# Kernel tuning notes

Measured on AMD Instinct MI355X. Metric: run time of the kernel, lower is better.

The kernel has to match this reference:

```python
"""Hybrid bidirectional encoder trunk, DEPTH consecutive layers.

Each layer: sandwich RMSNorm -> ONE combined input projection whose columns are
partitioned among four parallel head groups (A: differential attention, B: multi-head
latent attention, C: GQA with qk-RMSNorm and 2-D axial rotary, D: LongNet dilated
sliding-window attention) -> head-group outputs concatenated -> ONE output projection
-> post RMSNorm -> residual add; then sandwich-normed dense SwiGLU FFN. A T5 relative
position bias table (32 buckets, one column per head of A and D) is shared by all layers.
All mixers are bidirectional.

Inputs: x (BATCH, SEQ, D_MODEL) float32; per-layer weights stacked on a leading DEPTH axis.
Output: (BATCH, SEQ, D_MODEL).
"""
import math
import jax
import jax.numpy as jnp
from jax import lax
import numpy as np

D_MODEL = 2048
BATCH = 1
SEQ = 16384
DEPTH = 4

HEAD_DIM = 128
HEADS_PER_MIXER = D_MODEL // HEAD_DIM // 4
D_MIX = 4 * HEADS_PER_MIXER * HEAD_DIM
Q_BLOCK = 128
GRID_W = 64
NORM_EPS = 1e-6
ROPE_THETA = 10000.0

A_HEADS = HEADS_PER_MIXER
A_HALF = HEAD_DIM // 2
B_HEADS = HEADS_PER_MIXER
B_Q_RANK = 512
B_KV_RANK = 256
B_NOPE = 128
B_ROPE = 64
B_V = HEAD_DIM
C_HEADS = HEADS_PER_MIXER
C_KV_HEADS = C_HEADS // 2
D_HEADS = HEADS_PER_MIXER
D_PATTERNS = ((128, 1), (512, 4), (2048, 16))
D_PAD = max(w // 2 for w, _ in D_PATTERNS)

REL_BUCKETS = 32
REL_MAX_DIST = 1024
REL_HEADS = A_HEADS + D_HEADS

FFN_HIDDEN = -(-(8 * D_MODEL) // (3 * 256)) * 256

A_W = A_HEADS * HEAD_DIM
C_QW = C_HEADS * HEAD_DIM
C_KVW = C_KV_HEADS * HEAD_DIM
D_W = D_HEADS * HEAD_DIM
IN_SIZES = (A_W, A_W, A_W, B_Q_RANK, B_KV_RANK, B_ROPE, C_QW, C_KVW, C_KVW, D_W, D_W, D_W)
IN_COLS = sum(IN_SIZES)
SPLIT_POINTS = tuple(sum(IN_SIZES[:i + 1]) for i in range(len(IN_SIZES) - 1))


def _rmsnorm(x, g):
    xf = x.astype(jnp.float32)
    y = xf * lax.rsqrt(jnp.mean(xf * xf, axis=-1, keepdims=True) + NORM_EPS)
    return (y * g.astype(jnp.float32)).astype(x.dtype)


def _rope_cos_sin(pos, dim):
    inv = ROPE_THETA ** (-jnp.arange(0, dim, 2, dtype=jnp.float32) / dim)
    ang = pos.astype(jnp.float32)[:, None] * inv[None, :]
    return jnp.cos(ang), jnp.sin(ang)


def _apply_rope(x, cos, sin):
    half = x.shape[-1] // 2
    x1 = x[..., :half].astype(jnp.float32)
    x2 = x[..., half:].astype(jnp.float32)
    c = cos[None, :, None, :]
    s = sin[None, :, None, :]
    return jnp.concatenate([x1 * c - x2 * s, x2 * c + x1 * s], axis=-1).astype(x.dtype)


def _axial_rope(x, cos_r, sin_r, cos_c, sin_c):
    half = x.shape[-1] // 2
    return jnp.concatenate([_apply_rope(x[..., :half], cos_r, sin_r),
                            _apply_rope(x[..., half:], cos_c, sin_c)], axis=-1)


def _t5_bucket(rel):
    half = REL_BUCKETS // 2
    max_exact = half // 2
    ret = jnp.where(rel > 0, half, 0)
    n = jnp.abs(rel)
    nf = jnp.maximum(n, max_exact).astype(jnp.float32)
    large = max_exact + (jnp.log(nf / max_exact) / math.log(REL_MAX_DIST / max_exact)
                         * (half - max_exact)).astype(jnp.int32)
    large = jnp.minimum(large, half - 1)
    return ret + jnp.where(n < max_exact, n, large)


def _blocked_attention(q, k, v):
    b, s, hq, dq = q.shape
    hk = k.shape[2]
    g = hq // hk
    nb = s // Q_BLOCK
    scale = dq ** -0.5
    qblocks = jnp.swapaxes(q.reshape(b, nb, Q_BLOCK, hk, g, dq), 0, 1)

    def block(qb):
        logits = jnp.einsum('bqhgd,bkhd->bhgqk', qb, k).astype(jnp.float32) * scale
        p = jax.nn.softmax(logits, axis=-1)
        return jnp.einsum('bhgqk,bkhd->bqhgd', p.astype(v.dtype), v)

    o = lax.map(block, qblocks)
    return jnp.swapaxes(o, 0, 1).reshape(b, s, hq, v.shape[-1])


def _diff_attention(q, k, v, lam, bias_table):
    b, s = q.shape[0], q.shape[1]
    nb = s // Q_BLOCK
    scale = A_HALF ** -0.5
    kpos = jnp.arange(s, dtype=jnp.int32)
    qblocks = jnp.swapaxes(q.reshape(b, nb, Q_BLOCK, A_HEADS, 2, A_HALF), 0, 1)
    starts = jnp.arange(nb, dtype=jnp.int32) * Q_BLOCK

    def block(args):
        qb, start = args
        qpos = start + jnp.arange(Q_BLOCK, dtype=jnp.int32)
        bias = bias_table[_t5_bucket(kpos[None, :] - qpos[:, None])].astype(jnp.float32)
        logits = jnp.einsum('bqhmd,bkhmd->bmhqk', qb, k).astype(jnp.float32) * scale
        logits = logits + jnp.transpose(bias, (2, 0, 1))[None, None]
        p = jax.nn.softmax(logits, axis=-1)
        w = p[:, 0] - lam * p[:, 1]
        return jnp.einsum('bhqk,bkhd->bqhd', w.astype(v.dtype), v)

    o = lax.map(block, (qblocks, starts))
    return jnp.swapaxes(o, 0, 1).reshape(b, s, A_HEADS, HEAD_DIM)


def _dilated_offsets():
    rows = []
    for w, r in D_PATTERNS:
        n = (w // 2) // r
        rows.append(np.arange(-n, n + 1, dtype=np.int32) * r)
    return jnp.asarray(np.stack(rows))


def _dilated_attention(q, k, v, bias_table):
    b, s, h, d = q.shape
    nb = s // Q_BLOCK
    scale = d ** -0.5
    offs = _dilated_offsets()
    bias = jnp.transpose(bias_table[_t5_bucket(offs)], (0, 2, 1)).astype(jnp.float32)
    pad = ((0, 0), (D_PAD, D_PAD), (0, 0), (0, 0))
    kp = jnp.pad(k, pad)
    vp = jnp.pad(v, pad)
    qblocks = jnp.swapaxes(q.reshape(b, nb, Q_BLOCK, h, d), 0, 1)
    starts = jnp.arange(nb, dtype=jnp.int32) * Q_BLOCK

    def block(args):
        qb, start = args
        qpos = start + jnp.arange(Q_BLOCK, dtype=jnp.int32)
        kpos = qpos[:, None, None] + offs[None]
        valid = (kpos >= 0) & (kpos < s)
        kg = kp[:, kpos + D_PAD]
        vg = vp[:, kpos + D_PAD]
        logits = jnp.einsum('bqhd,bqpjhd->bqphj', qb, kg).astype(jnp.float32) * scale + bias[None, None]
        logits = jnp.where(valid[None, :, :, None, :], logits, -jnp.inf)
        lse = jax.nn.logsumexp(logits, axis=-1)
        p = jnp.exp(logits - lse[..., None])
        o = jnp.einsum('bqphj,bqpjhd->bqphd', p.astype(v.dtype), vg)
        alpha = jax.nn.softmax(lse, axis=2)
        return jnp.einsum('bqph,bqphd->bqhd', alpha.astype(v.dtype), o)

    o = lax.map(block, (qblocks, starts))
    return jnp.swapaxes(o, 0, 1).reshape(b, s, h, d)


def setup_inputs(seed: int = 0) -> dict:
    key = jax.random.key(seed)
    ks = jax.random.split(key, 18)
    f32 = jnp.float32

    def nrm(k, shape, scale):
        return jax.random.normal(k, shape, f32) * scale

    def gain(k, shape):
        return 1.0 + 0.02 * jax.random.normal(k, shape, f32)

    return {
        'x': nrm(ks[0], (BATCH, SEQ, D_MODEL), 1.0),
        'rel_bias': nrm(ks[1], (REL_BUCKETS, REL_HEADS), 0.5),
        'norm_mix_pre': gain(ks[2], (DEPTH, D_MODEL)),
        'norm_mix_post': gain(ks[3], (DEPTH, D_MODEL)),
        'norm_ffn_pre': gain(ks[4], (DEPTH, D_MODEL)),
        'norm_ffn_post': gain(ks[5], (DEPTH, D_MODEL)),
        'w_in': nrm(ks[6], (DEPTH, D_MODEL, IN_COLS), D_MODEL ** -0.5),
        'diff_lambda': nrm(ks[7], (DEPTH, 4, A_HALF), 0.1),
        'diff_subln': gain(ks[8], (DEPTH, HEAD_DIM)),
        'mla_q_norm': gain(ks[9], (DEPTH, B_Q_RANK)),
        'mla_kv_norm': gain(ks[10], (DEPTH, B_KV_RANK)),
        'mla_w_uq': nrm(ks[11], (DEPTH, B_Q_RANK, B_HEADS * (B_NOPE + B_ROPE)), B_Q_RANK ** -0.5),
        'mla_w_ukv': nrm(ks[12], (DEPTH, B_KV_RANK, B_HEADS * (B_NOPE + B_V)), B_KV_RANK ** -0.5),
        'gqa_q_norm': gain(ks[13], (DEPTH, HEAD_DIM)),
        'gqa_k_norm': gain(ks[14], (DEPTH, HEAD_DIM)),
        'w_out': nrm(ks[15], (DEPTH, D_MIX, D_MODEL), D_MIX ** -0.5),
        'w_gate_up': nrm(ks[16], (DEPTH, D_MODEL, 2 * FFN_HIDDEN), D_MODEL ** -0.5),
        'w_down': nrm(ks[17], (DEPTH, FFN_HIDDEN, D_MODEL), FFN_HIDDEN ** -0.5),
    }


def reference(x, rel_bias, norm_mix_pre, norm_mix_post, norm_ffn_pre, norm_ffn_post, w_in,
              diff_lambda, diff_subln, mla_q_norm, mla_kv_norm, mla_w_uq, mla_w_ukv,
              gqa_q_norm, gqa_k_norm, w_out, w_gate_up, w_down):
    b, s, _ = x.shape
    rows = s // GRID_W
    pos = jnp.arange(s, dtype=jnp.int32)
    row_idx = jnp.repeat(jnp.arange(rows, dtype=jnp.int32), GRID_W)
    col_idx = pos % GRID_W
    cos_1d, sin_1d = _rope_cos_sin(pos, B_ROPE)
    cos_r, sin_r = _rope_cos_sin(row_idx, HEAD_DIM // 2)
    cos_c, sin_c = _rope_cos_sin(col_idx, HEAD_DIM // 2)
    bias_a = rel_bias[:, :A_HEADS]
    bias_d = rel_bias[:, A_HEADS:]

    for l in range(DEPTH):
        h = _rmsnorm(x, norm_mix_pre[l])
        (a_q, a_k, a_v, b_cq, b_ckv, b_kpe, c_q, c_k, c_v, d_q, d_k, d_v) = jnp.split(
            h @ w_in[l], SPLIT_POINTS, axis=-1)

        lam_init = 0.8 - 0.6 * math.exp(-0.3 * l)
        lv = diff_lambda[l].astype(jnp.float32)
        lam = jnp.exp(jnp.sum(lv[0] * lv[1])) - jnp.exp(jnp.sum(lv[2] * lv[3])) + lam_init
        o_a = _diff_attention(a_q.reshape(b, s, A_HEADS, 2, A_HALF),
                              a_k.reshape(b, s, A_HEADS, 2, A_HALF),
                              a_v.reshape(b, s, A_HEADS, HEAD_DIM), lam, bias_a)
        o_a = _rmsnorm(o_a, diff_subln[l]) * (1.0 - lam_init)

        q_b = (_rmsnorm(b_cq, mla_q_norm[l]) @ mla_w_uq[l]).reshape(b, s, B_HEADS, B_NOPE + B_ROPE)
        kv_b = (_rmsnorm(b_ckv, mla_kv_norm[l]) @ mla_w_ukv[l]).reshape(b, s, B_HEADS, B_NOPE + B_V)
        q_b = jnp.concatenate([q_b[..., :B_NOPE], _apply_rope(q_b[..., B_NOPE:], cos_1d, sin_1d)], axis=-1)
        k_pe = jnp.broadcast_to(_apply_rope(b_kpe[:, :, None, :], cos_1d, sin_1d), (b, s, B_HEADS, B_ROPE))
        k_b = jnp.concatenate([kv_b[..., :B_NOPE], k_pe], axis=-1)
        o_b = _blocked_attention(q_b, k_b, kv_b[..., B_NOPE:])

        q_c = _axial_rope(_rmsnorm(c_q.reshape(b, s, C_HEADS, HEAD_DIM), gqa_q_norm[l]), cos_r, sin_r, cos_c, sin_c)
        k_c = _axial_rope(_rmsnorm(c_k.reshape(b, s, C_KV_HEADS, HEAD_DIM), gqa_k_norm[l]), cos_r, sin_r, cos_c, sin_c)
        o_c = _blocked_attention(q_c, k_c, c_v.reshape(b, s, C_KV_HEADS, HEAD_DIM))

        o_d = _dilated_attention(d_q.reshape(b, s, D_HEADS, HEAD_DIM),
                                 d_k.reshape(b, s, D_HEADS, HEAD_DIM),
                                 d_v.reshape(b, s, D_HEADS, HEAD_DIM), bias_d)

        mix = jnp.concatenate([o_a, o_b, o_c, o_d], axis=2).reshape(b, s, D_MIX)
        x = x + _rmsnorm(mix @ w_out[l], norm_mix_post[l])

        h = _rmsnorm(x, norm_ffn_pre[l])
        gate, up = jnp.split(h @ w_gate_up[l], 2, axis=-1)
        x = x + _rmsnorm((jax.nn.silu(gate) * up) @ w_down[l], norm_ffn_post[l])
    return x
```

## Files before the change

kernel.hip:

```cpp
#include <hip/hip_runtime.h>
#include <hip/hip_cooperative_groups.h>
#include <cstdio>
#include <cstdint>
namespace cg = cooperative_groups;

#ifndef MK_MULTI
#define MK_MULTI 0
#endif
#ifndef MK_PHMASK
#define MK_PHMASK 0xFFFFF
#endif
#define PHON(k) constexpr (((MK_PHMASK) >> (k)) & 1)
#ifndef MK_DUP_GEMM
#define MK_DUP_GEMM 1
#endif
#ifndef MK_DUP_ATT
#define MK_DUP_ATT 1
#endif

typedef unsigned short bf16_t;
typedef short bf16x8 __attribute__((ext_vector_type(8)));
typedef short s16x4 __attribute__((ext_vector_type(4)));
typedef float f32x2 __attribute__((ext_vector_type(2)));
typedef float f32x4 __attribute__((ext_vector_type(4)));
typedef float f32x16 __attribute__((ext_vector_type(16)));
typedef unsigned u32x2 __attribute__((ext_vector_type(2)));
typedef unsigned u32x4 __attribute__((ext_vector_type(4)));
#define LAS __attribute__((address_space(3)))

constexpr int S = 16384, DM = 2048, DEPTH = 4, NPROJ = 4928, LDP = 5120, FF = 5632, NGU = 2 * FF;
constexpr float EPS = 1e-6f;
constexpr int C_AQ = 0, C_AK = 512, C_AV = 1024, C_BCQ = 1536, C_BCKV = 2048, C_BKPE = 2304, C_CQ = 2368, C_CK = 2880, C_CV = 3136, C_DQ = 3392, C_DK = 3904, C_DV = 4416;
constexpr int TOFF = 1408, TBLN = 2824;

constexpr size_t MiB = 1u << 20;
constexpr size_t WS_PAR = 0, WS_TBLA = 1 * MiB, WS_TBLD = 1 * MiB + 65536, WS_COS = 2 * MiB, WS_SIN = 4 * MiB;
constexpr size_t WS_W = 8 * MiB, LW = 96 * MiB;
constexpr size_t W_IN = 0, W_UQ = 20 * MiB, W_UKV = 21 * MiB, W_OUT = 22 * MiB, W_GU = 30 * MiB, W_D = 74 * MiB;
constexpr size_t WS_H = 392 * MiB, WS_PROJ = 456 * MiB, WS_CQN = 616 * MiB, WS_CKVN = 632 * MiB, WS_KPE = 640 * MiB, WS_QC = 642 * MiB, WS_KC = 658 * MiB;
constexpr size_t WS_QB = 666 * MiB, WS_KVB = 690 * MiB, WS_MIX = 722 * MiB, WS_Y = 786 * MiB, WS_HID = 914 * MiB, WS_TMP = 1090 * MiB, WS_END = 1122 * MiB;

constexpr int LDS_BYTES = 163840;

__device__ __forceinline__ float bf2f(unsigned short b) { return __uint_as_float(((unsigned)b) << 16); }
__device__ __forceinline__ unsigned f2bf(float f) { unsigned u = __float_as_uint(f); return (u + 0x7fffu + ((u >> 16) & 1u)) >> 16; }
__device__ __forceinline__ unsigned pk2(float lo, float hi) { return f2bf(lo) | (f2bf(hi) << 16); }
__device__ __forceinline__ unsigned cvt_pk_bf16(float lo, float hi) { unsigned r; asm volatile("v_cvt_pk_bf16_f32 %0, %1, %2" : "=v"(r) : "v"(lo), "v"(hi)); return r; }
__device__ __forceinline__ float wave_sum(float v) {
#pragma unroll
    for (int o = 1; o < 64; o <<= 1) v += __shfl_xor(v, o);
    return v;
}

namespace pg8 {
constexpr int BM = 256, BK = 64, HALF = 128, HTB = HALF * BK * 2, STAGE_BYTES = 8 * HTB, NXCD = 8, WGM = 8;
__host__ __device__ __forceinline__ int lds_byte(int r, int c) { const int st = (r >> 4) * 2 + (c >> 5), rr = r & 15, cc = c & 31, ob = rr * 64 + cc * 2; return st * 1024 + (ob ^ (((ob >> 9) & 1) << 5)); }
__host__ __device__ __forceinline__ void stage_rc(int b, int& R, int& C) { const int st = b / 1024, sb = b % 1024, swz = sb ^ (((sb >> 9) & 1) << 5); R = (st >> 1) * 16 + swz / 64; C = (st & 1) * 32 + (swz % 64) / 2; }
__host__ __device__ __forceinline__ int perm32(int rho) { const int n = rho >> 4, i = rho & 15; return 8 * (i >> 2) + 4 * n + (i & 3); }

struct Unit { int pm, pn; };
struct Gemm { const bf16_t* A; const bf16_t* Bt; int M, N, K; };

struct StaticOrder {
    int nM, nN, nwg, G, c;
    __host__ __device__ void init(int M, int N, int G_, int c_) { nM = M / BM; nN = N / BM; nwg = nM * nN; G = G_; c = c_; }
    __host__ __device__ bool next(int i, Unit& u) const {
        const long L = (long)i * G + c; if (L >= nwg) return false;
        int wgid = (int)L; { const int q = nwg / NXCD, r = nwg % NXCD, xcd = wgid % NXCD, off = wgid / NXCD; wgid = (xcd < r ? xcd * (q + 1) : r * (q + 1) + (xcd - r) * q) + off; }
        const int nig = WGM * nN, gid = wgid / nig, fm = gid * WGM, gsz = (nM - fm) < WGM ? (nM - fm) : WGM;
        u.pm = fm + ((wgid % nig) % gsz); u.pn = (wgid % nig) / gsz; return true;
    }
    __device__ __forceinline__ void a_ready(const Unit&) const {}
    __device__ __forceinline__ void done(const Unit&) const {}
};

struct EpiBf16 {
    static constexpr bool PERM = true, AFTER_DRAIN = false;
    bf16_t* O; int ldc;
    __device__ __forceinline__ void operator()(const f32x4 (&acc)[2][2][4][2], const Unit& u, int wr, int wc, int fr, int fq) const {
        const int row0 = u.pm * BM + wr * 64 + fr; const int col0 = u.pn * BM + wc * 32 + 8 * fq;
#pragma unroll
        for (int ai = 0; ai < 2; ++ai)
#pragma unroll
            for (int m = 0; m < 4; ++m) { bf16_t* rowp = O + (size_t)(row0 + ai * HALF + m * 16) * ldc + col0;
#pragma unroll
                for (int bj = 0; bj < 2; ++bj) { const f32x4 v0 = acc[ai][bj][m][0], v1 = acc[ai][bj][m][1];
                    u32x4 w; w.x = cvt_pk_bf16(v0[0], v0[1]); w.y = cvt_pk_bf16(v0[2], v0[3]); w.z = cvt_pk_bf16(v1[0], v1[1]); w.w = cvt_pk_bf16(v1[2], v1[3]);
                    *(u32x4*)(rowp + bj * HALF) = w; } }
    }
};
struct EpiF32 {
    static constexpr bool PERM = false, AFTER_DRAIN = false;
    float* O; int ldc;
    __device__ __forceinline__ void operator()(const f32x4 (&acc)[2][2][4][2], const Unit& u, int wr, int wc, int fr, int fq) const {
        const int row0 = u.pm * BM + wr * 64 + fr; const int col0 = u.pn * BM + wc * 32 + 4 * fq;
#pragma unroll
        for (int ai = 0; ai < 2; ++ai)
#pragma unroll
            for (int m = 0; m < 4; ++m) { float* rowp = O + (size_t)(row0 + ai * HALF + m * 16) * ldc + col0;
#pragma unroll
                for (int bj = 0; bj < 2; ++bj)
#pragma unroll
                    for (int n = 0; n < 2; ++n) *(f32x4*)(rowp + bj * HALF + n * 16) = acc[ai][bj][m][n]; }
    }
};
__device__ __forceinline__ float silu_mul(float g, float u) {
    const float e = __builtin_amdgcn_exp2f(-g * 1.4426950408889634f);
    return g * __builtin_amdgcn_rcpf(1.0f + e) * u;
}
struct EpiSwiGLU {
    static constexpr bool PERM = true, AFTER_DRAIN = false;
    bf16_t* O; int ldc;
    __device__ __forceinline__ void operator()(const f32x4 (&acc)[2][2][4][2], const Unit& u, int wr, int wc, int fr, int fq) const {
        const int row0 = u.pm * BM + wr * 64 + fr; const int col0 = u.pn * HALF + wc * 32 + 8 * fq;
#pragma unroll
        for (int ai = 0; ai < 2; ++ai)
#pragma unroll
            for (int m = 0; m < 4; ++m) { bf16_t* rowp = O + (size_t)(row0 + ai * HALF + m * 16) * ldc + col0;
                const f32x4 g0 = acc[ai][0][m][0], g1 = acc[ai][0][m][1], u0 = acc[ai][1][m][0], u1 = acc[ai][1][m][1];
                u32x4 w; w.x = cvt_pk_bf16(silu_mul(g0[0], u0[0]), silu_mul(g0[1], u0[1])); w.y = cvt_pk_bf16(silu_mul(g0[2], u0[2]), silu_mul(g0[3], u0[3]));
                w.z = cvt_pk_bf16(silu_mul(g1[0], u1[0]), silu_mul(g1[1], u1[1])); w.w = cvt_pk_bf16(silu_mul(g1[2], u1[2]), silu_mul(g1[3], u1[3]));
                *(u32x4*)rowp = w; }
    }
};

template <class Epi, class Sched, bool ALIGN_EPI = false, bool SP2 = false>
__device__ __forceinline__ void gemm_phase(LAS unsigned char* lds, const Gemm g, const Sched& S, const Epi& E) {
    int tid_ = threadIdx.x; asm volatile("" : "+v"(tid_));
    const int tid = tid_, wid = __builtin_amdgcn_readfirstlane(tid >> 6), lane = tid & 63, wr = wid >> 2, wc = wid & 3, fr = lane & 15, fq = lane >> 4;
    int K_ = g.K; asm volatile("" : "+s"(K_));
    const int K = K_, nt = K / BK;
    unsigned voffA[2], voffB[2];
#pragma unroll
    for (int i = 0; i < 2; ++i) { int R, C; stage_rc(tid * 16 + i * 8192, R, C); const int Rb = Epi::PERM ? ((R & ~31) + perm32(R & 31)) : R;
        voffA[i] = (unsigned)(R * K + C) * 2u; voffB[i] = (unsigned)(Rb * K + C) * 2u; }
    const size_t kstep = (size_t)(BK * 2);
    const size_t hstep = (size_t)HALF * K * 2;
    const size_t tstep = 2 * hstep;
    const unsigned ldsw = (unsigned)wid * 1024u;
    const int aoff = lds_byte(wr * 64 + fr, fq * 8), boff = lds_byte(wc * 32 + fr, fq * 8);
#define PG8_SA(b, h) (((b) * 2 + (h)) * HTB)
#define PG8_SB(b, h) ((4 + (b) * 2 + (h)) * HTB)
#define PG8_STAGE(bufoff, gbase, voff) do { _Pragma("unroll") for (int _i = 0; _i < 2; ++_i) \
        __builtin_amdgcn_global_load_lds((const unsigned*)((const char*)(gbase) + (voff)[_i]), (LAS unsigned*)(lds + (bufoff) + ldsw + _i * 8192), 16, 0, 0); } while (0)
#define PG8_LDA(dst, b, h) do { _Pragma("unroll") for (int m = 0; m < 4; ++m) _Pragma("unroll") for (int k = 0; k < 2; ++k) dst[m][k] = *(const LAS bf16x8*)(lds + PG8_SA(b, h) + aoff + m * 2048 + k * 1024); } while (0)
#define PG8_LDB(dst, b, h) do { _Pragma("unroll") for (int n = 0; n < 2; ++n) _Pragma("unroll") for (int k = 0; k < 2; ++k) dst[n][k] = *(const LAS bf16x8*)(lds + PG8_SB(b, h) + boff + n * 2048 + k * 1024); } while (0)
#define PG8_MMA(ai, bj, At, Bt) do { __builtin_amdgcn_s_setprio(1); _Pragma("unroll") for (int m = 0; m < 4; ++m) _Pragma("unroll") for (int n = 0; n < 2; ++n) _Pragma("unroll") for (int k = 0; k < 2; ++k) \
        acc[ai][bj][m][n] = __builtin_amdgcn_mfma_f32_16x16x32_bf16(Bt[n][k], At[m][k], acc[ai][bj][m][n], 0, 0, 0); __builtin_amdgcn_s_setprio(0); } while (0)
#define PG8_WAIT_V(n) asm volatile("s_waitcnt vmcnt(" #n ")" ::: "memory")
#define PG8_WAIT_L(n) asm volatile("s_waitcnt lgkmcnt(" #n ")" ::: "memory")
#define PG8_BAR __builtin_amdgcn_s_barrier()
#define PG8_SCHED __builtin_amdgcn_sched_barrier(0)
    Unit cur, nxt; int ui = 0;
    if (!S.next(0, cur)) return;
    f32x4 acc[2][2][4][2];
#pragma unroll
    for (int a = 0; a < 2; ++a)
#pragma unroll
        for (int b = 0; b < 2; ++b)
#pragma unroll
            for (int m = 0; m < 4; ++m)
#pragma unroll
                for (int n = 0; n < 2; ++n) acc[a][b][m][n] = (f32x4){0.f, 0.f, 0.f, 0.f};
    bf16x8 At[4][2], B0[2][2], B1[2][2];
    const char* cA = (const char*)g.A + (size_t)cur.pm * tstep; const char* cB = (const char*)g.Bt + (size_t)cur.pn * tstep;
    S.a_ready(cur);
    if constexpr (SP2) {
        PG8_STAGE(PG8_SB(0, 0), cB, voffB); PG8_STAGE(PG8_SB(0, 1), cB + hstep, voffB); PG8_STAGE(PG8_SA(0, 0), cA, voffA); PG8_STAGE(PG8_SA(0, 1), cA + hstep, voffA);
        if (wr == 1) PG8_BAR;
        PG8_WAIT_V(2); PG8_BAR;
        PG8_STAGE(PG8_SB(1, 0), cB + kstep, voffB); PG8_STAGE(PG8_SA(1, 0), cA + kstep, voffA); PG8_STAGE(PG8_SB(1, 1), cB + hstep + kstep, voffB);
        PG8_WAIT_V(6); PG8_BAR;
    } else {
        PG8_STAGE(PG8_SB(0, 0), cB, voffB); PG8_STAGE(PG8_SA(0, 0), cA, voffA); PG8_STAGE(PG8_SB(0, 1), cB + hstep, voffB); PG8_STAGE(PG8_SA(0, 1), cA + hstep, voffA);
        if (wr == 1) PG8_BAR;
        PG8_WAIT_V(4); PG8_BAR;
        PG8_STAGE(PG8_SB(1, 0), cB + kstep, voffB); PG8_STAGE(PG8_SA(1, 0), cA + kstep, voffA); PG8_STAGE(PG8_SB(1, 1), cB + hstep + kstep, voffB);
        PG8_WAIT_V(6); PG8_BAR;
    }
    for (;;) {
        const bool has_next = S.next(ui + 1, nxt);
        const char* nA = has_next ? (const char*)g.A + (size_t)nxt.pm * tstep : cA; const char* nB = has_next ? (const char*)g.Bt + (size_t)nxt.pn * tstep : cB;
        for (int t = 0; t < nt; t += 2) {
            const bool last = (t == nt - 2);
            const char* a1 = cA + (size_t)(t + 1) * kstep;
            const char* a2 = last ? nA : cA + (size_t)(t + 2) * kstep; const char* b2 = last ? nB : cB + (size_t)(t + 2) * kstep;
            const char* a3 = a2 + kstep; const char* b3 = b2 + kstep;
            if (last && has_next) S.a_ready(nxt);
            if constexpr (SP2) {
            PG8_LDB(B0, 0, 0); PG8_LDB(B1, 0, 1); PG8_SCHED; PG8_LDA(At, 0, 0); PG8_STAGE(PG8_SA(1, 1), a1 + hstep, voffA);
            PG8_WAIT_V(8); PG8_WAIT_L(0); PG8_BAR; PG8_MMA(0, 0, At, B0); PG8_MMA(0, 1, At, B1); PG8_BAR; PG8_SCHED;
            PG8_LDA(At, 0, 1); PG8_STAGE(PG8_SB(0, 0), b2, voffB); PG8_STAGE(PG8_SB(0, 1), b2 + hstep, voffB); PG8_STAGE(PG8_SA(0, 0), a2, voffA);
            PG8_WAIT_V(8); PG8_WAIT_L(0); PG8_BAR; PG8_MMA(1, 0, At, B0); PG8_MMA(1, 1, At, B1); PG8_BAR; PG8_SCHED;
            PG8_LDB(B0, 1, 0); PG8_LDB(B1, 1, 1); PG8_SCHED; PG8_LDA(At, 1, 0); PG8_STAGE(PG8_SA(0, 1), a2 + hstep, voffA);
            PG8_WAIT_V(8); PG8_WAIT_L(0); PG8_BAR; PG8_MMA(0, 0, At, B0); PG8_MMA(0, 1, At, B1); PG8_BAR; PG8_SCHED;
            PG8_LDA(At, 1, 1); PG8_STAGE(PG8_SB(1, 0), b3, voffB); PG8_STAGE(PG8_SB(1, 1), b3 + hstep, voffB); PG8_STAGE(PG8_SA(1, 0), a3, voffA);
            PG8_WAIT_V(8); PG8_WAIT_L(0); PG8_BAR; PG8_MMA(1, 0, At, B0); PG8_MMA(1, 1, At, B1); PG8_BAR; PG8_SCHED;
            } else {
            PG8_LDB(B0, 0, 0); PG8_SCHED; PG8_LDA(At, 0, 0); PG8_STAGE(PG8_SA(1, 1), a1 + hstep, voffA);
            PG8_WAIT_L(8); PG8_BAR; PG8_WAIT_L(0); PG8_MMA(0, 0, At, B0); PG8_BAR; PG8_SCHED;
            PG8_LDB(B1, 0, 1); PG8_STAGE(PG8_SB(0, 0), b2, voffB);
            PG8_BAR; PG8_WAIT_L(0); PG8_MMA(0, 1, At, B1); PG8_BAR;
            PG8_LDA(At, 0, 1); PG8_STAGE(PG8_SA(0, 0), a2, voffA);
            PG8_BAR; PG8_WAIT_L(0); PG8_MMA(1, 0, At, B0); PG8_BAR; PG8_SCHED;
            PG8_STAGE(PG8_SB(0, 1), b2 + hstep, voffB);
            PG8_WAIT_V(6); PG8_BAR; PG8_MMA(1, 1, At, B1); PG8_BAR;
            PG8_LDB(B0, 1, 0); PG8_SCHED; PG8_LDA(At, 1, 0); PG8_STAGE(PG8_SA(0, 1), a2 + hstep, voffA);
            PG8_WAIT_L(8); PG8_BAR; PG8_WAIT_L(0); PG8_MMA(0, 0, At, B0); PG8_BAR; PG8_SCHED;
            PG8_LDB(B1, 1, 1); PG8_STAGE(PG8_SB(1, 0), b3, voffB);
            PG8_BAR; PG8_WAIT_L(0); PG8_MMA(0, 1, At, B1); PG8_BAR;
            PG8_LDA(At, 1, 1); PG8_STAGE(PG8_SA(1, 0), a3, voffA);
            PG8_BAR; PG8_WAIT_L(0); PG8_MMA(1, 0, At, B0); PG8_BAR; PG8_SCHED;
            PG8_STAGE(PG8_SB(1, 1), b3 + hstep, voffB);
            PG8_WAIT_V(6); PG8_BAR; PG8_MMA(1, 1, At, B1); PG8_BAR;
            }
        }
        if constexpr (ALIGN_EPI) { if (wr == 0) PG8_BAR; }
        if constexpr (!Epi::AFTER_DRAIN) { E(acc, cur, wr, wc, fr, fq); S.done(cur); }
        if (!has_next) break;
#pragma unroll
        for (int a = 0; a < 2; ++a)
#pragma unroll
            for (int b = 0; b < 2; ++b)
#pragma unroll
                for (int m = 0; m < 4; ++m)
#pragma unroll
                    for (int n = 0; n < 2; ++n) acc[a][b][m][n] = (f32x4){0.f, 0.f, 0.f, 0.f};
        cur = nxt; cA = nA; cB = nB; ++ui;
        if constexpr (ALIGN_EPI) { if (wr == 1) PG8_BAR; }
    }
    PG8_WAIT_V(0);
    if constexpr (!ALIGN_EPI) { if (wr == 0) PG8_BAR; }
    PG8_BAR;
#undef PG8_SA
#undef PG8_SB
#undef PG8_STAGE
#undef PG8_LDA
#undef PG8_LDB
#undef PG8_MMA
#undef PG8_WAIT_V
#undef PG8_WAIT_L
#undef PG8_BAR
#undef PG8_SCHED
}
}

namespace att {
constexpr int NW = 8, QBLK = 32, KVBLK = 64;
constexpr int SHM_V = KVBLK * 128 * 2;
#define SBAR() __builtin_amdgcn_sched_barrier(0)
__device__ __forceinline__ int crow(int r, int hi) { return (r & 3) + 8 * (r >> 2) + 4 * hi; }
__device__ __forceinline__ unsigned cvtpk(float lo, float hi) { unsigned r; asm volatile("v_cvt_pk_bf16_f32 %0, %1, %2" : "=v"(r) : "v"(lo), "v"(hi)); return r; }

constexpr float THR2 = 8.0f * 1.4426950408889634f;
template <bool FIRST>
__device__ __forceinline__ void partialSM(f32x16& p0, f32x16& p1, float& mC, float& alpha) {
  float pmax = p0[0];
#pragma unroll
  for (int r = 1; r < 16; ++r) pmax = fmaxf(pmax, p0[r]);
#pragma unroll
  for (int r = 0; r < 16; ++r) pmax = fmaxf(pmax, p1[r]);
  { auto rr = __builtin_amdgcn_permlane32_swap(__float_as_uint(pmax), __float_as_uint(pmax), false, false);
    pmax = fmaxf(__uint_as_float(rr[0]), __uint_as_float(rr[1])); }
  if (!FIRST && __builtin_expect(__all(pmax <= THR2), 1)) { alpha = 1.f; }
  else { const float delta = FIRST ? fmaxf(pmax, -200.f) : fmaxf(pmax, 0.f); alpha = FIRST ? 1.f : __builtin_amdgcn_exp2f(-delta); mC += delta;
#pragma unroll
    for (int r = 0; r < 16; ++r) p0[r] -= delta;
#pragma unroll
    for (int r = 0; r < 16; ++r) p1[r] -= delta; }
#pragma unroll
  for (int r = 0; r < 16; ++r) p0[r] = __builtin_amdgcn_exp2f(p0[r]);
}
__device__ __forceinline__ void finishSM(f32x16& p0, f32x16& p1, float alpha, float& l_reg, bf16x8& pa0, bf16x8& pa1, bf16x8& pa2, bf16x8& pa3) {
#pragma unroll
  for (int r = 0; r < 16; ++r) p1[r] = __builtin_amdgcn_exp2f(p1[r]);
  float ps = 0;
#pragma unroll
  for (int r = 0; r < 16; ++r) ps += p0[r];
#pragma unroll
  for (int r = 0; r < 16; ++r) ps += p1[r];
  { auto rr = __builtin_amdgcn_permlane32_swap(__float_as_uint(ps), __float_as_uint(ps), false, false);
    ps = __uint_as_float(rr[0]) + __uint_as_float(rr[1]); }
  l_reg = l_reg * alpha + ps;
#define PK4(P, BASE, OUT) do { unsigned a0 = cvtpk(P[BASE + 0], P[BASE + 1]), a1 = cvtpk(P[BASE + 2], P[BASE + 3]);   \
    unsigned b0 = cvtpk(P[BASE + 4], P[BASE + 5]), b1 = cvtpk(P[BASE + 6], P[BASE + 7]);                              \
    auto r0 = __builtin_amdgcn_permlane32_swap(a0, b0, false, false); auto r1 = __builtin_amdgcn_permlane32_swap(a1, b1, false, false); \
    u32x4 w = {r0[0], r1[0], r0[1], r1[1]}; OUT = *reinterpret_cast<bf16x8*>(&w); } while (0)
  PK4(p0, 0, pa0); PK4(p0, 8, pa1); PK4(p1, 0, pa2); PK4(p1, 8, pa3);
#undef PK4
}
template <int NDQ, int NQL>
__device__ __forceinline__ void qkt(f32x16& p0, f32x16& p1, const f32x16& negm, const char* Ks, const bf16x8* qr, const char* qls, int r32, int hi) {
  constexpr int ROWB = NDQ * 32, NQR = NDQ - NQL;
#pragma unroll
  for (int d0 = 0; d0 < NDQ; ++d0) { const int cb = (d0 * 16 + hi * 8) * 2;
    bf16x8 b0 = *reinterpret_cast<const bf16x8*>(Ks + r32 * ROWB + (cb ^ ((r32 & 7) << 4)));
    bf16x8 b1 = *reinterpret_cast<const bf16x8*>(Ks + (32 + r32) * ROWB + (cb ^ ((r32 & 7) << 4)));
    bf16x8 q;
    if constexpr (NQL > 0) { if (d0 < NQR) q = qr[d0 < NQR ? d0 : 0]; else q = *reinterpret_cast<const bf16x8*>(qls + (d0 - NQR) * 1024); }
    else q = qr[d0];
    if (d0 == 0) { p0 = __builtin_amdgcn_mfma_f32_32x32x16_bf16(b0, q, negm, 0, 0, 0); p1 = __builtin_amdgcn_mfma_f32_32x32x16_bf16(b1, q, negm, 0, 0, 0); }
    else { p0 = __builtin_amdgcn_mfma_f32_32x32x16_bf16(b0, q, p0, 0, 0, 0); p1 = __builtin_amdgcn_mfma_f32_32x32x16_bf16(b1, q, p1, 0, 0, 0); } }
}
__device__ __forceinline__ int v_st(int k, int c) { const int kk = (k & ~0xC) | ((k & 4) << 1) | ((k & 8) >> 1); return ((kk >> 3) * 4 + (c >> 5)) * 512 + ((kk & 7) * 32 + (c & 31)) * 2; }
__device__ __forceinline__ int v_rd_base(int lane) { return ((lane & 3) << 3) | (((lane >> 2) & 3) << 6) | (((lane >> 4) & 1) << 5) | (((lane >> 5) & 1) << 8); }
constexpr int v_rd_off(int d0, int ks, int half) { return d0 * 512 + ks * 4096 + half * 2048; }
template <int OFF> __device__ __forceinline__ s16x4 tr_read(int vb) {
  s16x4 r; asm volatile("ds_read_b64_tr_b16 %0, %1 offset:%2" : "=&v"(r) : "v"(vb), "i"(OFF) : "memory"); return r;
}
template <int D0> __device__ __forceinline__ void pv_one(f32x16& od, int vb, bf16x8 pa0, bf16x8 pa1, bf16x8 pa2, bf16x8 pa3) {
  const s16x4 l0 = tr_read<v_rd_off(D0, 0, 0)>(vb), h0 = tr_read<v_rd_off(D0, 0, 1)>(vb), l1 = tr_read<v_rd_off(D0, 1, 0)>(vb), h1 = tr_read<v_rd_off(D0, 1, 1)>(vb);
  const s16x4 l2 = tr_read<v_rd_off(D0, 2, 0)>(vb), h2 = tr_read<v_rd_off(D0, 2, 1)>(vb), l3 = tr_read<v_rd_off(D0, 3, 0)>(vb), h3 = tr_read<v_rd_off(D0, 3, 1)>(vb);
  asm volatile("s_waitcnt lgkmcnt(0)" ::: "memory"); SBAR();
#define PK(L, H) (bf16x8){L[0], L[1], L[2], L[3], H[0], H[1], H[2], H[3]}
  od = __builtin_amdgcn_mfma_f32_32x32x16_bf16(pa0, PK(l0, h0), od, 0, 0, 0);
  od = __builtin_amdgcn_mfma_f32_32x32x16_bf16(pa1, PK(l1, h1), od, 0, 0, 0);
  od = __builtin_amdgcn_mfma_f32_32x32x16_bf16(pa2, PK(l2, h2), od, 0, 0, 0);
  od = __builtin_amdgcn_mfma_f32_32x32x16_bf16(pa3, PK(l3, h3), od, 0, 0, 0);
#undef PK
}
__device__ __forceinline__ void pv_d0(f32x16* o, int vb, bf16x8 pa0, bf16x8 pa1, bf16x8 pa2, bf16x8 pa3) {
  pv_one<0>(o[0], vb, pa0, pa1, pa2, pa3); pv_one<1>(o[1], vb, pa0, pa1, pa2, pa3); pv_one<2>(o[2], vb, pa0, pa1, pa2, pa3); pv_one<3>(o[3], vb, pa0, pa1, pa2, pa3);
}

constexpr int LDS_K_OFF = 2 * SHM_V, LDS_WS_OFF = LDS_K_OFF + 2 * 12 * 2048, LDS_TBL_OFF = LDS_WS_OFF + NW * 64 * 4, LDS_Q_OFF = LDS_TBL_OFF + ((TBLN * 4 + 15) / 16) * 16;
static_assert(LDS_Q_OFF + NW * 8192 <= 163840, "attention LDS map");

template <int NDQ, int BIAS, int EPI, int SDEPTH, int NQL = 0>
__device__ __forceinline__ void attn_unit(const bf16_t* __restrict__ Qb, int ldq, const bf16_t* __restrict__ Kh, int ldk, const bf16_t* __restrict__ K2, int ldk2,
                                          const bf16_t* __restrict__ Vh, int ldv, int kbeg, int nkeys, int q0, const float* __restrict__ tblg, float cb_lo, float cb_hi,
                                          bf16_t* __restrict__ Obf, int ldo, float* __restrict__ tmp, float lam, const float* __restrict__ subln, float post, char* lds) {
  constexpr int ROWB = NDQ * 32, SHM_K = 64 * ROWB;
  int tid_ = threadIdx.x; asm volatile("" : "+v"(tid_));
  const int tid = tid_, wid = tid >> 6, lane = tid & 63, r32 = lane & 31, hi = lane >> 5;
  char* V_lds = lds; char* K_lds = lds + LDS_K_OFF;
  float* ws = (float*)(lds + LDS_WS_OFF) + wid * 64; float* li_l = ws; float* al_l = ws + 32;
  float* tbl_l = (float*)(lds + LDS_TBL_OFF);
  __syncthreads();
  if constexpr (BIAS) { for (int i = tid; i < TBLN; i += 512) tbl_l[i] = tblg[i]; }
  float mC = 0.f, l_reg = 0, nm_cur = 0.f; f32x16 o[4] = {}; f32x16 negm = {}; bf16x8 qr[NDQ - NQL];
  const bf16_t* Qw = Qb + (long)(wid * QBLK + r32) * ldq + hi * 8;
  char* qls = lds + LDS_Q_OFF + wid * 8192 + lane * 16;
#pragma unroll
  for (int d0 = 0; d0 < NDQ - NQL; ++d0) qr[d0] = *reinterpret_cast<const bf16x8*>(Qw + d0 * 16);
#pragma unroll
  for (int d0 = NDQ - NQL; d0 < NDQ; ++d0) *reinterpret_cast<bf16x8*>(qls + (d0 - (NDQ - NQL)) * 1024) = *reinterpret_cast<const bf16x8*>(Qw + d0 * 16);
  const int sr = tid >> 4, sc = (tid & 15) * 8, vst0 = v_st(sr, sc), vst1 = v_st(32 + sr, sc);
  const int sr8 = tid >> 3, sc8 = (tid & 7) * 8;
  const int vb0 = (int)(uintptr_t)V_lds + v_rd_base(lane);
  const int qlane = q0 + wid * QBLK + r32;
  struct { bf16x8 vs0, vs1, ks0, ks1, ks2; } sr_[SDEPTH];
#define KSWZ(row, colB) ((row) * ROWB + ((colB) ^ (((row) & 7) << 4)))
#define SLOAD(i, k0) do { sr_[i].vs0 = *reinterpret_cast<const bf16x8*>(&Vh[(long)((k0) + sr) * ldv + sc]); sr_[i].vs1 = *reinterpret_cast<const bf16x8*>(&Vh[(long)((k0) + 32 + sr) * ldv + sc]); \
    if constexpr (NDQ == 4) { sr_[i].ks0 = *reinterpret_cast<const bf16x8*>(&Kh[(long)((k0) + sr8) * ldk + sc8]); } \
    else { sr_[i].ks0 = *reinterpret_cast<const bf16x8*>(&Kh[(long)((k0) + sr) * ldk + sc]); sr_[i].ks1 = *reinterpret_cast<const bf16x8*>(&Kh[(long)((k0) + 32 + sr) * ldk + sc]); \
      if constexpr (NDQ == 12) { sr_[i].ks2 = *reinterpret_cast<const bf16x8*>(&K2[(long)((k0) + sr8) * ldk2 + sc8]); } } } while (0)
#define SWRITE(b, i) do { *(bf16x8*)(V_lds + (b) * SHM_V + vst0) = sr_[i].vs0; *(bf16x8*)(V_lds + (b) * SHM_V + vst1) = sr_[i].vs1; \
    if constexpr (NDQ == 4) { *(bf16x8*)(K_lds + (b) * SHM_K + KSWZ(sr8, sc8 * 2)) = sr_[i].ks0; } \
    else { *(bf16x8*)(K_lds + (b) * SHM_K + KSWZ(sr, sc * 2)) = sr_[i].ks0; *(bf16x8*)(K_lds + (b) * SHM_K + KSWZ(32 + sr, sc * 2)) = sr_[i].ks1; \
      if constexpr (NDQ == 12) { *(bf16x8*)(K_lds + (b) * SHM_K + KSWZ(sr8, 256 + sc8 * 2)) = sr_[i].ks2; } } } while (0)
#define SWAIT() do { if constexpr (SDEPTH == 2) { if constexpr (NDQ == 4) asm volatile("s_waitcnt vmcnt(3)" ::: "memory"); else if constexpr (NDQ == 8) asm volatile("s_waitcnt vmcnt(4)" ::: "memory"); else asm volatile("s_waitcnt vmcnt(5)" ::: "memory"); } \
    else asm volatile("s_waitcnt vmcnt(0)" ::: "memory"); } while (0)
#define RESC(a) do { if (__any((a) < 1.f)) { if (hi == 0) al_l[r32] = (a); asm volatile("s_waitcnt lgkmcnt(0)" ::: "memory"); \
    _Pragma("unroll") for (int d = 0; d < 4; ++d) _Pragma("unroll") for (int r = 0; r < 16; ++r) o[d][r] *= al_l[crow(r, hi)]; } } while (0)
#define BIASADD(P0, P1, kt0) do { if constexpr (BIAS) { const int dlo_ = (kt0) - q0 - 255, dhi_ = (kt0) + 63 - q0; \
    if (!(dlo_ >= 1024) && !(dhi_ <= -1024)) { const float* tb_ = tbl_l + ((kt0) - qlane + TOFF + 4 * hi); \
      _Pragma("unroll") for (int r = 0; r < 16; ++r) { P0[r] += tb_[(r & 3) + 8 * (r >> 2)]; P1[r] += tb_[32 + (r & 3) + 8 * (r >> 2)]; } } } } while (0)
#define NEGM_UPD(kt0) do { float nmj_ = -mC; if constexpr (BIAS) { const int dlo_ = (kt0) - q0 - 255, dhi_ = (kt0) + 63 - q0; if (dlo_ >= 1024) nmj_ += cb_hi; else if (dhi_ <= -1024) nmj_ += cb_lo; } \
    if (__any(nmj_ != nm_cur)) { nm_cur = nmj_; _Pragma("unroll") for (int r = 0; r < 16; ++r) negm[r] = nmj_; } } while (0)
  f32x16 pA0, pA1, pB0, pB1; float alA, alB; bf16x8 pa0, pa1, pa2, pa3; const int NT = nkeys / KVBLK;
  constexpr int SE = 0, SO = SDEPTH - 1;
  SLOAD(SE, kbeg); asm volatile("s_waitcnt vmcnt(0)" ::: "memory"); SWRITE(0, SE); __syncthreads();
  NEGM_UPD(kbeg); qkt<NDQ, NQL>(pA0, pA1, negm, K_lds, qr, qls, r32, hi); BIASADD(pA0, pA1, kbeg); partialSM<true>(pA0, pA1, mC, alA);
  SLOAD(SO, kbeg + KVBLK); if constexpr (SDEPTH == 2) { if (2 < NT) SLOAD(SE, kbeg + 2 * KVBLK); }
  SWAIT(); SWRITE(1, SO); __syncthreads();
  for (int j = 1; j + 1 < NT; j += 2) {
    NEGM_UPD(kbeg + j * KVBLK); SBAR(); qkt<NDQ, NQL>(pB0, pB1, negm, K_lds + SHM_K, qr, qls, r32, hi);
    finishSM(pA0, pA1, alA, l_reg, pa0, pa1, pa2, pa3); SBAR();
    SLOAD(SO, kbeg + (j + SDEPTH) * KVBLK); SBAR();
    pv_d0(o, vb0, pa0, pa1, pa2, pa3); BIASADD(pB0, pB1, kbeg + j * KVBLK); partialSM<false>(pB0, pB1, mC, alB);
    __syncthreads(); SWAIT(); SWRITE(0, SE);
    RESC(alB); __syncthreads();
    NEGM_UPD(kbeg + (j + 1) * KVBLK); SBAR(); qkt<NDQ, NQL>(pA0, pA1, negm, K_lds, qr, qls, r32, hi);
    finishSM(pB0, pB1, alB, l_reg, pa0, pa1, pa2, pa3); SBAR();
    if (SDEPTH == 1 || j + 3 < NT) SLOAD(SE, kbeg + (j + 1 + SDEPTH) * KVBLK); SBAR();
    pv_d0(o, vb0 + (int)SHM_V, pa0, pa1, pa2, pa3); BIASADD(pA0, pA1, kbeg + (j + 1) * KVBLK); partialSM<false>(pA0, pA1, mC, alA);
    __syncthreads(); SWAIT(); SWRITE(1, SO);
    RESC(alA); __syncthreads();
  }
  NEGM_UPD(kbeg + (NT - 1) * KVBLK); SBAR(); qkt<NDQ, NQL>(pB0, pB1, negm, K_lds + SHM_K, qr, qls, r32, hi);
  finishSM(pA0, pA1, alA, l_reg, pa0, pa1, pa2, pa3); SBAR();
  pv_d0(o, vb0, pa0, pa1, pa2, pa3); BIASADD(pB0, pB1, kbeg + (NT - 1) * KVBLK); partialSM<false>(pB0, pB1, mC, alB);
  __syncthreads(); RESC(alB);
  finishSM(pB0, pB1, alB, l_reg, pa0, pa1, pa2, pa3); SBAR();
  pv_d0(o, vb0 + (int)SHM_V, pa0, pa1, pa2, pa3);
  if (hi == 0) li_l[r32] = l_reg; asm volatile("s_waitcnt lgkmcnt(0)" ::: "memory");
  float rli[16];
#pragma unroll
  for (int r = 0; r < 16; ++r) rli[r] = __builtin_amdgcn_rcpf(li_l[crow(r, hi)]);
  if constexpr (EPI == 0) {
    bf16_t* Ow = Obf + (long)(wid * QBLK) * ldo;
#pragma unroll
    for (int r = 0; r < 16; ++r) { const int orow = crow(r, hi);
#pragma unroll
      for (int d0 = 0; d0 < 4; ++d0) Ow[(long)orow * ldo + d0 * 32 + r32] = (bf16_t)f2bf(o[d0][r] * rli[r]); }
  } else if constexpr (EPI == 1) {
    float* Tw = tmp + (wid * QBLK) * 128;
#pragma unroll
    for (int r = 0; r < 16; ++r) { const int orow = crow(r, hi);
#pragma unroll
      for (int d0 = 0; d0 < 4; ++d0) Tw[orow * 128 + d0 * 32 + r32] = o[d0][r] * rli[r]; }
  } else {
    const float* Tw = tmp + (wid * QBLK) * 128; bf16_t* Ow = Obf + (long)(wid * QBLK) * ldo;
    float sg[4];
#pragma unroll
    for (int d0 = 0; d0 < 4; ++d0) sg[d0] = subln[d0 * 32 + r32] * post;
#pragma unroll
    for (int r = 0; r < 16; ++r) { const int orow = crow(r, hi); float v[4]; float ss = 0.f;
#pragma unroll
      for (int d0 = 0; d0 < 4; ++d0) { v[d0] = Tw[orow * 128 + d0 * 32 + r32] - lam * (o[d0][r] * rli[r]); ss += v[d0] * v[d0]; }
      ss += __shfl_xor(ss, 1); ss += __shfl_xor(ss, 2); ss += __shfl_xor(ss, 4); ss += __shfl_xor(ss, 8); ss += __shfl_xor(ss, 16);
      const float rs = rsqrtf(ss * (1.0f / 128.0f) + EPS);
#pragma unroll
      for (int d0 = 0; d0 < 4; ++d0) Ow[(long)orow * ldo + d0 * 32 + r32] = (bf16_t)f2bf(v[d0] * rs * sg[d0]); }
  }
#undef KSWZ
#undef SLOAD
#undef SWRITE
#undef SWAIT
#undef RESC
#undef BIASADD
#undef NEGM_UPD
}
}

__device__ __forceinline__ void transpose_item(const float* __restrict__ W, int K, int N, bf16_t* __restrict__ WT, int k0, int n0, int drow0, float wscale, LAS float* scr, int lane) {
    float tv[32];
#pragma unroll
    for (int i = 0; i < 32; ++i) { const int kk = 2 * i + (lane >> 5); tv[i] = W[(size_t)(k0 + kk) * N + n0 + (lane & 31)]; }
#pragma unroll
    for (int i = 0; i < 32; ++i) { const int kk = 2 * i + (lane >> 5); scr[kk * 33 + (lane & 31)] = tv[i] * wscale; }
    asm volatile("s_waitcnt lgkmcnt(0)" ::: "memory");
    const int c = lane & 7;
#pragma unroll
    for (int j = 0; j < 4; ++j) { const int n = (lane >> 3) + 8 * j; const LAS float* s = scr + (8 * c) * 33 + n;
        u32x4 o; o.x = pk2(s[0 * 33], s[1 * 33]); o.y = pk2(s[2 * 33], s[3 * 33]); o.z = pk2(s[4 * 33], s[5 * 33]); o.w = pk2(s[6 * 33], s[7 * 33]);
        *(u32x4*)(WT + (size_t)(drow0 + n) * K + k0 + 8 * c) = o; }
    asm volatile("s_waitcnt lgkmcnt(0)" ::: "memory");
}
constexpr float QS_A = 0.125f * 1.4426950408889634f, QS_B = 0.07216878364870322f * 1.4426950408889634f, QS_CD = 0.08838834764831845f * 1.4426950408889634f;
template <int MODE>
__device__ __forceinline__ void transpose_matrix(const float* __restrict__ W, int K, int N, bf16_t* __restrict__ WT, LAS float* scr, int lane, int gw, int NGW) {
    const int nblk = N / 32, nitems = (K / 64) * nblk;
    for (int it = gw; it < nitems; it += NGW) { const int kb = it / nblk, nb = it % nblk, n0 = 32 * nb; int drow0 = n0;
        if (MODE == 1) { const int c = n0 < FF ? n0 : n0 - FF; drow0 = 256 * (c / 128) + (c % 128) + (n0 < FF ? 0 : 128); }
        float wscale = 1.0f;
        if (MODE == 2) { if (n0 < C_AK) wscale = QS_A; else if (n0 >= C_DQ && n0 < C_DK) wscale = QS_CD; }
        if (MODE == 3) wscale = QS_B;
        transpose_item(W, K, N, WT, 64 * kb, n0, drow0, wscale, scr, lane); }
}
__device__ __forceinline__ int t5_bucket(int d) {
    const int ret = d > 0 ? 16 : 0; const int n = d < 0 ? -d : d;
    if (n < 8) return ret + n;
    const float v = logf((float)n / 8.0f) / 4.852030263919617f * 8.0f;
    int large = 8 + (int)v; if (large > 15) large = 15;
    return ret + large;
}
__device__ __forceinline__ void norm_row(const float* __restrict__ xrow, const float* __restrict__ g, bf16_t* __restrict__ hrow, int lane) {
    f32x4 v[8]; float ss = 0.f;
#pragma unroll
    for (int j = 0; j < 8; ++j) { v[j] = ((const f32x4*)xrow)[lane + 64 * j]; ss += (v[j].x * v[j].x + v[j].y * v[j].y) + (v[j].z * v[j].z + v[j].w * v[j].w); }
    const float rs = rsqrtf(wave_sum(ss) * (1.0f / DM) + EPS);
#pragma unroll
    for (int j = 0; j < 8; ++j) { const f32x4 gg = ((const f32x4*)g)[lane + 64 * j];
        u32x2 w; w.x = pk2(v[j].x * rs * gg.x, v[j].y * rs * gg.y); w.y = pk2(v[j].z * rs * gg.z, v[j].w * rs * gg.w); ((u32x2*)hrow)[lane + 64 * j] = w; }
}
template <int NR>
__device__ __forceinline__ void norm_add_rows(const bf16_t* __restrict__ Yb, const float* xi, float* xo, const float* __restrict__ gpost,
                                              const float* __restrict__ gpre, bf16_t* __restrict__ Hb, int row0, int rstride, int lane) {
    u32x2 yb[NR][8]; f32x4 v[NR][8];
#pragma unroll
    for (int q = 0; q < NR; ++q) { const size_t ro = (size_t)(row0 + q * rstride) * DM;
#pragma unroll
        for (int j = 0; j < 8; ++j) yb[q][j] = ((const u32x2*)(Yb + ro))[lane + 64 * j];
#pragma unroll
        for (int j = 0; j < 8; ++j) v[q][j] = ((const f32x4*)(xi + ro))[lane + 64 * j]; }
    f32x4 gp[8];
#pragma unroll
    for (int j = 0; j < 8; ++j) gp[j] = ((const f32x4*)gpost)[lane + 64 * j];
#pragma unroll
    for (int q = 0; q < NR; ++q) { const size_t ro = (size_t)(row0 + q * rstride) * DM;
        f32x4 y[8]; float ss = 0.f;
#pragma unroll
        for (int j = 0; j < 8; ++j) { y[j].x = __uint_as_float(yb[q][j].x << 16); y[j].y = __uint_as_float(yb[q][j].x & 0xffff0000u); y[j].z = __uint_as_float(yb[q][j].y << 16); y[j].w = __uint_as_float(yb[q][j].y & 0xffff0000u);
            ss += (y[j].x * y[j].x + y[j].y * y[j].y) + (y[j].z * y[j].z + y[j].w * y[j].w); }
        const float rs = rsqrtf(wave_sum(ss) * (1.0f / DM) + EPS);
        float ss2 = 0.f;
#pragma unroll
        for (int j = 0; j < 8; ++j) { v[q][j] = v[q][j] + y[j] * rs * gp[j]; ((f32x4*)(xo + ro))[lane + 64 * j] = v[q][j];
            ss2 += (v[q][j].x * v[q][j].x + v[q][j].y * v[q][j].y) + (v[q][j].z * v[q][j].z + v[q][j].w * v[q][j].w); }
        if (gpre) {
            const float rs2 = rsqrtf(wave_sum(ss2) * (1.0f / DM) + EPS);
#pragma unroll
            for (int j = 0; j < 8; ++j) { const f32x4 gg = ((const f32x4*)gpre)[lane + 64 * j];
                u32x2 w; w.x = pk2(v[q][j].x * rs2 * gg.x, v[q][j].y * rs2 * gg.y); w.y = pk2(v[q][j].z * rs2 * gg.z, v[q][j].w * rs2 * gg.w); ((u32x2*)(Hb + ro))[lane + 64 * j] = w; }
        }
    }
}

__device__ __forceinline__ void head_norm_axial(const bf16_t* __restrict__ src, bf16_t* __restrict__ dst, const float* __restrict__ g, const float* __restrict__ COS, const float* __restrict__ SIN, int row, int t, float oscale) {
    float v[8];
#pragma unroll
    for (int s = 0; s < 4; ++s) { const unsigned w = *(const unsigned*)(src + 32 * s + 2 * t); v[2 * s] = bf2f((unsigned short)(w & 0xffff)); v[2 * s + 1] = bf2f((unsigned short)(w >> 16)); }
    float ss = 0.f;
#pragma unroll
    for (int i = 0; i < 8; ++i) ss += v[i] * v[i];
    ss += __shfl_xor(ss, 1); ss += __shfl_xor(ss, 2); ss += __shfl_xor(ss, 4); ss += __shfl_xor(ss, 8);
    const float rs = rsqrtf(ss * (1.0f / 128.0f) + EPS);
#pragma unroll
    for (int s = 0; s < 4; ++s) { v[2 * s] *= rs * oscale * g[32 * s + 2 * t]; v[2 * s + 1] *= rs * oscale * g[32 * s + 2 * t + 1]; }
    const int pr = row >> 6, pc = row & 63;
    float o[8];
#pragma unroll
    for (int e = 0; e < 2; ++e) { const int i = 2 * t + e;
        { const float c = COS[pr * 32 + i], s = SIN[pr * 32 + i]; const float x1 = v[e], x2 = v[2 + e]; o[e] = x1 * c - x2 * s; o[2 + e] = x2 * c + x1 * s; }
        { const float c = COS[pc * 32 + i], s = SIN[pc * 32 + i]; const float x1 = v[4 + e], x2 = v[6 + e]; o[4 + e] = x1 * c - x2 * s; o[6 + e] = x2 * c + x1 * s; } }
#pragma unroll
    for (int s = 0; s < 4; ++s) *(unsigned*)(dst + 32 * s + 2 * t) = pk2(o[2 * s], o[2 * s + 1]);
}

struct Args { const float* in[18]; float* out; unsigned char* ws; int ph_lo, ph_hi; };

__global__ void __launch_bounds__(512, 2) mega_fwd(Args args) {
    extern __shared__ __attribute__((aligned(16))) unsigned char lds[];
    const int G = gridDim.x, bid = blockIdx.x, NGW = G * 8;
    typedef const __attribute__((address_space(4))) Args* KArgP;
    LAS unsigned char* ldsl = (LAS unsigned char*)lds;
#define x_in (kap->in[0])
#define rel_bias (kap->in[1])
#define norm_mix_pre (kap->in[2])
#define norm_mix_post (kap->in[3])
#define norm_ffn_pre (kap->in[4])
#define norm_ffn_post (kap->in[5])
#define w_in (kap->in[6])
#define diff_lambda (kap->in[7])
#define diff_subln (kap->in[8])
#define mla_q_norm (kap->in[9])
#define mla_kv_norm (kap->in[10])
#define mla_w_uq (kap->in[11])
#define mla_w_ukv (kap->in[12])
#define gqa_q_norm (kap->in[13])
#define gqa_k_norm (kap->in[14])
#define w_out (kap->in[15])
#define w_gate_up (kap->in[16])
#define w_down (kap->in[17])
#define xres (kap->out)
#define ws (kap->ws)
#define PAR ((float*)(ws + WS_PAR))
#define TBLA ((float*)(ws + WS_TBLA))
#define TBLD ((float*)(ws + WS_TBLD))
#define COS ((float*)(ws + WS_COS))
#define SIN ((float*)(ws + WS_SIN))
#define H ((bf16_t*)(ws + WS_H))
#define PROJ ((bf16_t*)(ws + WS_PROJ))
#define CQN ((bf16_t*)(ws + WS_CQN))
#define CKVN ((bf16_t*)(ws + WS_CKVN))
#define KPE ((bf16_t*)(ws + WS_KPE))
#define QC ((bf16_t*)(ws + WS_QC))
#define KC ((bf16_t*)(ws + WS_KC))
#define QB ((bf16_t*)(ws + WS_QB))
#define KVB ((bf16_t*)(ws + WS_KVB))
#define MIX ((bf16_t*)(ws + WS_MIX))
#define Y ((bf16_t*)(ws + WS_Y))
#define HID ((bf16_t*)(ws + WS_HID))
#define TMP ((float*)(ws + WS_TMP))
#define wl (ws + WS_W + (size_t)l * LW)

    const int lo = args.ph_lo, hi_ph = args.ph_hi; int ph = 0;
#define PH_BEGIN if (ph >= lo && ph < hi_ph) { KArgP kap = (KArgP)__builtin_amdgcn_kernarg_segment_ptr(); asm volatile("" : "+s"(kap)); \
    int tid_ = threadIdx.x; asm volatile("" : "+v"(tid_)); const int tid = tid_, lane = tid & 63, wave = __builtin_amdgcn_readfirstlane(tid >> 6), gw = bid * 8 + wave; (void)lane; (void)gw;
#define PH_END } if (ph >= lo && ph + 1 < hi_ph) { cg::this_grid().sync(); } ++ph;

    PH_BEGIN
    if PHON(0) {
        LAS float* scr = (LAS float*)(ldsl + wave * 16384);
        for (int l = 0; l < DEPTH; ++l) {
            transpose_matrix<2>(w_in + (size_t)l * DM * NPROJ, DM, NPROJ, (bf16_t*)(wl + W_IN), scr, lane, gw, NGW);
            transpose_matrix<3>(mla_w_uq + (size_t)l * 512 * 768, 512, 768, (bf16_t*)(wl + W_UQ), scr, lane, gw, NGW);
            transpose_matrix<0>(mla_w_ukv + (size_t)l * 256 * 1024, 256, 1024, (bf16_t*)(wl + W_UKV), scr, lane, gw, NGW);
            transpose_matrix<0>(w_out + (size_t)l * DM * DM, DM, DM, (bf16_t*)(wl + W_OUT), scr, lane, gw, NGW);
            transpose_matrix<1>(w_gate_up + (size_t)l * DM * NGU, DM, NGU, (bf16_t*)(wl + W_GU), scr, lane, gw, NGW);
            transpose_matrix<0>(w_down + (size_t)l * FF * DM, FF, DM, (bf16_t*)(wl + W_D), scr, lane, gw, NGW);
            { u32x4* z = (u32x4*)((bf16_t*)(wl + W_IN) + (size_t)NPROJ * DM); const int n16 = (LDP - NPROJ) * DM * 2 / 16;
              for (int i = bid * 512 + tid; i < n16; i += G * 512) z[i] = (u32x4){0u, 0u, 0u, 0u}; }
        }
        const int gt = bid * 512 + tid, NT_ = G * 512;
        for (int i = gt; i < 4 * TBLN; i += NT_) { const int h = i / TBLN, d = (i % TBLN) - TOFF; const int b = t5_bucket(d);
            TBLA[i] = rel_bias[b * 8 + h] * 1.4426950408889634f;
            const int n = d < 0 ? -d : d; int mult = (n <= 64 ? 1 : 0) + (((n & 3) == 0 && n <= 256) ? 1 : 0) + (((n & 15) == 0 && n <= 1024) ? 1 : 0);
            TBLD[i] = mult ? (rel_bias[b * 8 + 4 + h] + logf((float)mult)) * 1.4426950408889634f : -1e30f; }
        for (int i = gt; i < S * 32; i += NT_) { const int pos = i >> 5, f = i & 31;
            const float inv = (float)pow(10000.0, -(double)(2 * f) / 64.0); const float ang = (float)pos * inv;
            COS[i] = (float)cos((double)ang); SIN[i] = (float)sin((double)ang); }
        if (bid == 0 && tid < DEPTH) { const float* lv = diff_lambda + tid * 256; float s1 = 0.f, s2 = 0.f;
            for (int i = 0; i < 64; ++i) { s1 += lv[i] * lv[64 + i]; s2 += lv[128 + i] * lv[192 + i]; }
            const float lam_init = 0.8f - 0.6f * expf(-0.3f * (float)tid);
            PAR[tid] = expf(s1) - expf(s2) + lam_init; PAR[4 + tid] = lam_init; }
        for (int row = gw; row < S; row += NGW) norm_row(x_in + (size_t)row * DM, norm_mix_pre, H + (size_t)row * DM, lane);
    }
    PH_END

    for (int l = 0; l < DEPTH; ++l) {
        PH_BEGIN
        if PHON(1) for (int rep_ = 0; rep_ < MK_DUP_GEMM; ++rep_) { pg8::Gemm g{H, (const bf16_t*)(wl + W_IN), S, LDP, DM}; pg8::StaticOrder So; So.init(S, LDP, G, bid);
          pg8::EpiBf16 E{PROJ, LDP};
          pg8::gemm_phase<pg8::EpiBf16, pg8::StaticOrder, true, true>(ldsl, g, So, E); }
        PH_END
        PH_BEGIN
        if PHON(2) for (int row = gw; row < S; row += NGW) {
            const bf16_t* pr = PROJ + (size_t)row * LDP;
            { const u32x4 raw = *(const u32x4*)(pr + C_BCQ + lane * 8); float v[8];
              v[0] = __uint_as_float(raw.x << 16); v[1] = __uint_as_float(raw.x & 0xffff0000u); v[2] = __uint_as_float(raw.y << 16); v[3] = __uint_as_float(raw.y & 0xffff0000u);
              v[4] = __uint_as_float(raw.z << 16); v[5] = __uint_as_float(raw.z & 0xffff0000u); v[6] = __uint_as_float(raw.w << 16); v[7] = __uint_as_float(raw.w & 0xffff0000u);
              float ss = 0.f;
#pragma unroll
              for (int i = 0; i < 8; ++i) ss += v[i] * v[i];
              const float rs = rsqrtf(wave_sum(ss) * (1.0f / 512.0f) + EPS);
              const f32x4 g0 = *(const f32x4*)(mla_q_norm + l * 512 + lane * 8), g1 = *(const f32x4*)(mla_q_norm + l * 512 + lane * 8 + 4);
              u32x4 w; w.x = pk2(v[0] * rs * g0.x, v[1] * rs * g0.y); w.y = pk2(v[2] * rs * g0.z, v[3] * rs * g0.w); w.z = pk2(v[4] * rs * g1.x, v[5] * rs * g1.y); w.w = pk2(v[6] * rs * g1.z, v[7] * rs * g1.w);
              *(u32x4*)(CQN + (size_t)row * 512 + lane * 8) = w; }
            { const u32x2 raw = *(const u32x2*)(pr + C_BCKV + lane * 4); float v[4];
              v[0] = __uint_as_float(raw.x << 16); v[1] = __uint_as_float(raw.x & 0xffff0000u); v[2] = __uint_as_float(raw.y << 16); v[3] = __uint_as_float(raw.y & 0xffff0000u);
              float ss = v[0] * v[0] + v[1] * v[1] + v[2] * v[2] + v[3] * v[3];
              const float rs = rsqrtf(wave_sum(ss) * (1.0f / 256.0f) + EPS);
              const f32x4 g0 = *(const f32x4*)(mla_kv_norm + l * 256 + lane * 4);
              u32x2 w; w.x = pk2(v[0] * rs * g0.x, v[1] * rs * g0.y); w.y = pk2(v[2] * rs * g0.z, v[3] * rs * g0.w);
              *(u32x2*)(CKVN + (size_t)row * 256 + lane * 4) = w; }
            if (lane < 32) { const float x1 = bf2f(pr[C_BKPE + lane]), x2 = bf2f(pr[C_BKPE + 32 + lane]); const float c = COS[row * 32 + lane], s = SIN[row * 32 + lane];
              KPE[(size_t)row * 64 + lane] = (bf16_t)f2bf(x1 * c - x2 * s); KPE[(size_t)row * 64 + 32 + lane] = (bf16_t)f2bf(x2 * c + x1 * s); }
            { const int hd = lane >> 4, t = lane & 15;
              head_norm_axial(pr + C_CQ + hd * 128, QC + (size_t)row * 512 + hd * 128, gqa_q_norm + l * 128, COS, SIN, row, t, QS_CD);
              const int hk = hd & 1;
              if (lane < 32) head_norm_axial(pr + C_CK + hk * 128, KC + (size_t)row * 256 + hk * 128, gqa_k_norm + l * 128, COS, SIN, row, t, 1.0f); }
        }
        PH_END
        PH_BEGIN
        if PHON(3) { pg8::Gemm g{CQN, (const bf16_t*)(wl + W_UQ), S, 768, 512}; pg8::StaticOrder So; So.init(S, 768, G, bid);
          pg8::EpiBf16 E{QB, 768};
          pg8::gemm_phase<pg8::EpiBf16, pg8::StaticOrder, true, true>(ldsl, g, So, E); }
        if PHON(4) { pg8::Gemm g{CKVN, (const bf16_t*)(wl + W_UKV), S, 1024, 256}; pg8::StaticOrder So; So.init(S, 1024, G, bid);
          pg8::EpiBf16 E{KVB, 1024};
          pg8::gemm_phase<pg8::EpiBf16, pg8::StaticOrder, true, true>(ldsl, g, So, E); }
        PH_END
        PH_BEGIN
        if PHON(5) for (int row = gw; row < S; row += NGW) {
#pragma unroll
            for (int e = 0; e < 2; ++e) { const int p = lane + 64 * e, hd = p >> 5, i = p & 31; bf16_t* q = QB + (size_t)row * 768 + hd * 192 + 128 + i;
                const float x1 = bf2f(q[0]), x2 = bf2f(q[32]); const float c = COS[row * 32 + i], s = SIN[row * 32 + i];
                q[0] = (bf16_t)f2bf(x1 * c - x2 * s); q[32] = (bf16_t)f2bf(x2 * c + x1 * s); }
        }
        PH_END
        PH_BEGIN
        for (int rep_ = 0; rep_ < MK_DUP_ATT; ++rep_) {
            const float lam = PAR[l], lam_init = PAR[4 + l];
            const float L2E = 1.4426950408889634f;
            if PHON(6) for (int u = bid; u < 256; u += G) { const int xq = u & 7, hd = xq & 3, qb = (u >> 3) + 32 * (xq >> 2), q0 = qb * 256;
                { const float sc = 0.125f; float* tmpu = TMP + (size_t)u * 256 * 128;
                  const float cb_lo = rel_bias[15 * 8 + hd] * L2E, cb_hi = rel_bias[31 * 8 + hd] * L2E;
                  att::attn_unit<4, 1, 1, 1>(PROJ + (size_t)q0 * LDP + C_AQ + hd * 128, LDP, PROJ + C_AK + hd * 128, LDP, nullptr, 0, PROJ + C_AV + hd * 128, LDP,
                                           0, S, q0, TBLA + hd * TBLN, cb_lo, cb_hi, nullptr, 0, tmpu, 0.f, nullptr, 0.f, (char*)lds);
                  att::attn_unit<4, 1, 2, 1>(PROJ + (size_t)q0 * LDP + C_AQ + hd * 128 + 64, LDP, PROJ + C_AK + hd * 128 + 64, LDP, nullptr, 0, PROJ + C_AV + hd * 128, LDP,
                                           0, S, q0, TBLA + hd * TBLN, cb_lo, cb_hi, MIX + (size_t)q0 * DM + hd * 128, DM, tmpu, lam, diff_subln + l * 128, 1.0f - lam_init, (char*)lds); }
            }
            if PHON(7) for (int u = bid; u < 256; u += G) { const int xq = u & 7, hd = xq & 3, qb = (u >> 3) + 32 * (xq >> 2), q0 = qb * 256;
                { const float sc = 0.07216878364870322f;
                  att::attn_unit<12, 0, 0, 1, 8>(QB + (size_t)q0 * 768 + hd * 192, 768, KVB + hd * 256, 1024, KPE, 64, KVB + hd * 256 + 128, 1024,
                                            0, S, q0, nullptr, 0.f, 0.f, MIX + (size_t)q0 * DM + 512 + hd * 128, DM, nullptr, 0.f, nullptr, 0.f, (char*)lds); }
            }
            if PHON(8) for (int u = bid; u < 256; u += G) { const int xq = u & 7, hd = xq & 3, qb = (u >> 3) + 32 * (xq >> 2), q0 = qb * 256;
                { const float sc = 0.08838834764831845f;
                  att::attn_unit<8, 0, 0, 1>(QC + (size_t)q0 * 512 + hd * 128, 512, KC + (hd >> 1) * 128, 256, nullptr, 0, PROJ + C_CV + (hd >> 1) * 128, LDP,
                                           0, S, q0, nullptr, 0.f, 0.f, MIX + (size_t)q0 * DM + 1024 + hd * 128, DM, nullptr, 0.f, nullptr, 0.f, (char*)lds); }
            }
            if PHON(9) for (int u = bid; u < 256; u += G) { const int xq = u & 7, hd = xq & 3, qb = (u >> 3) + 32 * (xq >> 2), q0 = qb * 256;
                { const float sc = 0.08838834764831845f;
                  const int kb = q0 - 1024 < 0 ? 0 : q0 - 1024, ke = q0 + 256 + 1024 > S ? S : q0 + 256 + 1024;
                  att::attn_unit<8, 1, 0, 1>(PROJ + (size_t)q0 * LDP + C_DQ + hd * 128, LDP, PROJ + C_DK + hd * 128, LDP, nullptr, 0, PROJ + C_DV + hd * 128, LDP,
                                           kb, ke - kb, q0, TBLD + hd * TBLN, 0.f, 0.f, MIX + (size_t)q0 * DM + 1536 + hd * 128, DM, nullptr, 0.f, nullptr, 0.f, (char*)lds); }
            }
            __syncthreads();
        }
        PH_END
        PH_BEGIN
        if PHON(10) for (int rep_ = 0; rep_ < MK_DUP_GEMM; ++rep_) { pg8::Gemm g{MIX, (const bf16_t*)(wl + W_OUT), S, DM, DM}; pg8::StaticOrder So; So.init(S, DM, G, bid);
          pg8::EpiBf16 E{Y, DM};
          pg8::gemm_phase<pg8::EpiBf16, pg8::StaticOrder, true, true>(ldsl, g, So, E); }
        PH_END
        PH_BEGIN
        if PHON(11) { int row = gw;
            for (; row + NGW < S; row += 2 * NGW) norm_add_rows<2>(Y, (l == 0 ? x_in : xres), xres, norm_mix_post + l * DM, norm_ffn_pre + l * DM, H, row, NGW, lane);
            for (; row < S; row += NGW) norm_add_rows<1>(Y, (l == 0 ? x_in : xres), xres, norm_mix_post + l * DM, norm_ffn_pre + l * DM, H, row, NGW, lane); }
        PH_END
        PH_BEGIN
        if PHON(12) for (int rep_ = 0; rep_ < MK_DUP_GEMM; ++rep_) { pg8::Gemm g{H, (const bf16_t*)(wl + W_GU), S, NGU, DM}; pg8::StaticOrder So; So.init(S, NGU, G, bid);
          pg8::EpiSwiGLU E{HID, FF};
          pg8::gemm_phase<pg8::EpiSwiGLU, pg8::StaticOrder, true, true>(ldsl, g, So, E); }
        PH_END
        PH_BEGIN
        if PHON(13) for (int rep_ = 0; rep_ < MK_DUP_GEMM; ++rep_) { pg8::Gemm g{HID, (const bf16_t*)(wl + W_D), S, DM, FF}; pg8::StaticOrder So; So.init(S, DM, G, bid);
          pg8::EpiBf16 E{Y, DM};
          pg8::gemm_phase<pg8::EpiBf16, pg8::StaticOrder, true, true>(ldsl, g, So, E); }
        PH_END
        PH_BEGIN
        if PHON(14) { int row = gw; const float* gnext = (l + 1 < DEPTH) ? norm_mix_pre + (l + 1) * DM : nullptr;
            for (; row + NGW < S; row += 2 * NGW) norm_add_rows<2>(Y, xres, xres, norm_ffn_post + l * DM, gnext, H, row, NGW, lane);
            for (; row < S; row += NGW) norm_add_rows<1>(Y, xres, xres, norm_ffn_post + l * DM, gnext, H, row, NGW, lane); }
        PH_END
    }
#undef PH_BEGIN
#undef PH_END
}
#undef x_in
#undef rel_bias
#undef norm_mix_pre
#undef norm_mix_post
#undef norm_ffn_pre
#undef norm_ffn_post
#undef w_in
#undef diff_lambda
#undef diff_subln
#undef mla_q_norm
#undef mla_kv_norm
#undef mla_w_uq
#undef mla_w_ukv
#undef gqa_q_norm
#undef gqa_k_norm
#undef w_out
#undef w_gate_up
#undef w_down
#undef xres
#undef ws
#undef PAR
#undef TBLA
#undef TBLD
#undef COS
#undef SIN
#undef H
#undef PROJ
#undef CQN
#undef CKVN
#undef KPE
#undef QC
#undef KC
#undef QB
#undef KVB
#undef MIX
#undef Y
#undef HID
#undef TMP
#undef wl

constexpr int N_PHASES = 1 + DEPTH * 10;

extern "C" void kernel_launch(void* const* d_in, const int* in_sizes, int n_in, void* d_out, int out_size, void* d_ws, size_t ws_size, hipStream_t stream) {
    static int grid = 0;
    if (grid == 0) {
        if (n_in != 18 || in_sizes[0] != S * DM || out_size != S * DM || ws_size < WS_END) {
            fprintf(stderr, "kernel_launch: unexpected shapes (n_in %d, in0 %d, out %d, ws %zu < %zu)\n", n_in, n_in > 0 ? in_sizes[0] : -1, out_size, ws_size, (size_t)WS_END); grid = -1; return; }
        int dev = 0, cus = 0, per_cu = 0;
        if (hipGetDevice(&dev) != hipSuccess || hipDeviceGetAttribute(&cus, hipDeviceAttributeMultiprocessorCount, dev) != hipSuccess) { grid = -1; return; }
        if (hipFuncSetAttribute((const void*)mega_fwd, hipFuncAttributeMaxDynamicSharedMemorySize, LDS_BYTES) != hipSuccess) { fprintf(stderr, "kernel_launch: hipFuncSetAttribute failed\n"); grid = -1; return; }
        if (hipOccupancyMaxActiveBlocksPerMultiprocessor(&per_cu, (const void*)mega_fwd, 512, LDS_BYTES) != hipSuccess || per_cu < 1) { fprintf(stderr, "kernel_launch: occupancy query says %d\n", per_cu); per_cu = 1; }
        (void)hipGetLastError();
        grid = cus;
    }
    if (grid < 0) return;
    Args a{};
    for (int i = 0; i < 18; ++i) a.in[i] = (const float*)d_in[i];
    a.out = (float*)d_out; a.ws = (unsigned char*)d_ws;
#if MK_MULTI
    for (int p = 0; p < N_PHASES; ++p) { a.ph_lo = p; a.ph_hi = p + 1; hipLaunchKernelGGL(mega_fwd, dim3(grid), dim3(512), LDS_BYTES, stream, a); }
#else
    a.ph_lo = 0; a.ph_hi = N_PHASES;
    void* kargs[] = {&a};
    hipError_t e = hipLaunchCooperativeKernel((const void*)mega_fwd, dim3(grid), dim3(512), kargs, LDS_BYTES, stream);
    if (e != hipSuccess) fprintf(stderr, "kernel_launch: cooperative launch failed: %s (grid %d)\n", hipGetErrorString(e), grid);
#endif
}
```

Before: 16.28 ms.

## Fuse differential attention halves, fold MLA query rope into attention, drop phase

Differential attention now runs both 64-dim halves in one pass over K/V (attn_unit_A2), which removes the second streaming of K/V and the fp32 temp round trip. MLA query rotary is applied while loading Q inside the attention kernel, so the separate rope phase and its grid sync go away. Wave reductions use ds_swizzle and permlane32_swap instead of shfl_xor, and thread ids are rebuilt from a scalar wave index plus mbcnt. The cost is more register pressure from two output accumulators and somewhat riskier numerics in the fused path.

```diff
diff --git a/kernel.hip b/kernel.hip
--- a/kernel.hip
+++ b/kernel.hip
@@ -46,10 +46,12 @@
 __device__ __forceinline__ unsigned f2bf(float f) { unsigned u = __float_as_uint(f); return (u + 0x7fffu + ((u >> 16) & 1u)) >> 16; }
 __device__ __forceinline__ unsigned pk2(float lo, float hi) { return f2bf(lo) | (f2bf(hi) << 16); }
 __device__ __forceinline__ unsigned cvt_pk_bf16(float lo, float hi) { unsigned r; asm volatile("v_cvt_pk_bf16_f32 %0, %1, %2" : "=v"(r) : "v"(lo), "v"(hi)); return r; }
+__device__ __forceinline__ int lane_id_v() { int l; asm volatile("v_mbcnt_lo_u32_b32 %0, -1, 0\n\tv_mbcnt_hi_u32_b32 %0, -1, %0" : "=v"(l)); return l; }
+template <int M> __device__ __forceinline__ float swz_xor(float v) { return __int_as_float(__builtin_amdgcn_ds_swizzle(__float_as_int(v), (M << 10) | 0x1f)); }
 __device__ __forceinline__ float wave_sum(float v) {
-#pragma unroll
-    for (int o = 1; o < 64; o <<= 1) v += __shfl_xor(v, o);
-    return v;
+    v += swz_xor<1>(v); v += swz_xor<2>(v); v += swz_xor<4>(v); v += swz_xor<8>(v); v += swz_xor<16>(v);
+    auto rr = __builtin_amdgcn_permlane32_swap(__float_as_uint(v), __float_as_uint(v), false, false);
+    return __uint_as_float(rr[0]) + __uint_as_float(rr[1]);
 }
 
 namespace pg8 {
@@ -125,8 +127,8 @@
 };
 
 template <class Epi, class Sched, bool ALIGN_EPI = false, bool SP2 = false>
-__device__ __forceinline__ void gemm_phase(LAS unsigned char* lds, const Gemm g, const Sched& S, const Epi& E) {
-    int tid_ = threadIdx.x; asm volatile("" : "+v"(tid_));
+__device__ __forceinline__ void gemm_phase(LAS unsigned char* lds, const Gemm g, const Sched& S, const Epi& E, const int wave0) {
+    int tid_ = wave0 * 64 + lane_id_v();
     const int tid = tid_, wid = __builtin_amdgcn_readfirstlane(tid >> 6), lane = tid & 63, wr = wid >> 2, wc = wid & 3, fr = lane & 15, fq = lane >> 4;
     int K_ = g.K; asm volatile("" : "+s"(K_));
     const int K = K_, nt = K / BK;
@@ -326,12 +328,12 @@
 constexpr int LDS_K_OFF = 2 * SHM_V, LDS_WS_OFF = LDS_K_OFF + 2 * 12 * 2048, LDS_TBL_OFF = LDS_WS_OFF + NW * 64 * 4, LDS_Q_OFF = LDS_TBL_OFF + ((TBLN * 4 + 15) / 16) * 16;
 static_assert(LDS_Q_OFF + NW * 8192 <= 163840, "attention LDS map");
 
-template <int NDQ, int BIAS, int EPI, int SDEPTH, int NQL = 0>
+template <int NDQ, int BIAS, int EPI, int SDEPTH, int NQL = 0, int ROPEQ = 0>
 __device__ __forceinline__ void attn_unit(const bf16_t* __restrict__ Qb, int ldq, const bf16_t* __restrict__ Kh, int ldk, const bf16_t* __restrict__ K2, int ldk2,
                                           const bf16_t* __restrict__ Vh, int ldv, int kbeg, int nkeys, int q0, const float* __restrict__ tblg, float cb_lo, float cb_hi,
-                                          bf16_t* __restrict__ Obf, int ldo, float* __restrict__ tmp, float lam, const float* __restrict__ subln, float post, char* lds) {
+                                          bf16_t* __restrict__ Obf, int ldo, float* __restrict__ tmp, float lam, const float* __restrict__ subln, float post, char* lds, const int wave0, const float* __restrict__ cosp = nullptr, const float* __restrict__ sinp = nullptr) {
   constexpr int ROWB = NDQ * 32, SHM_K = 64 * ROWB;
-  int tid_ = threadIdx.x; asm volatile("" : "+v"(tid_));
+  int tid_ = wave0 * 64 + lane_id_v();
   const int tid = tid_, wid = tid >> 6, lane = tid & 63, r32 = lane & 31, hi = lane >> 5;
   char* V_lds = lds; char* K_lds = lds + LDS_K_OFF;
   float* ws = (float*)(lds + LDS_WS_OFF) + wid * 64; float* li_l = ws; float* al_l = ws + 32;
@@ -343,8 +345,26 @@
   char* qls = lds + LDS_Q_OFF + wid * 8192 + lane * 16;
 #pragma unroll
   for (int d0 = 0; d0 < NDQ - NQL; ++d0) qr[d0] = *reinterpret_cast<const bf16x8*>(Qw + d0 * 16);
+  if constexpr (ROPEQ) {
+    static_assert(NDQ == 12 && NQL >= 4, "ROPEQ: MLA layout");
+#pragma unroll
+    for (int d0 = NDQ - NQL; d0 < 8; ++d0) *reinterpret_cast<bf16x8*>(qls + (d0 - (NDQ - NQL)) * 1024) = *reinterpret_cast<const bf16x8*>(Qw + d0 * 16);
+    const int qrow = q0 + wid * QBLK + r32;
+#pragma unroll
+    for (int pr = 0; pr < 2; ++pr) {
+      const bf16x8 xa = *reinterpret_cast<const bf16x8*>(Qw + (8 + pr) * 16), xb = *reinterpret_cast<const bf16x8*>(Qw + (10 + pr) * 16);
+      const float* cp = cosp + (size_t)qrow * 32 + pr * 16 + hi * 8; const float* sp = sinp + (size_t)qrow * 32 + pr * 16 + hi * 8;
+      const f32x4 c0 = *(const f32x4*)cp, c1 = *(const f32x4*)(cp + 4), s0 = *(const f32x4*)sp, s1 = *(const f32x4*)(sp + 4);
+      float ya[8], yb[8];
+#pragma unroll
+      for (int t = 0; t < 8; ++t) { const float x1 = bf2f((unsigned short)xa[t]), x2 = bf2f((unsigned short)xb[t]); const float c = t < 4 ? c0[t & 3] : c1[t & 3], sn = t < 4 ? s0[t & 3] : s1[t & 3];
+        ya[t] = x1 * c - x2 * sn; yb[t] = x2 * c + x1 * sn; }
+      u32x4 wa = {pk2(ya[0], ya[1]), pk2(ya[2], ya[3]), pk2(ya[4], ya[5]), pk2(ya[6], ya[7])}, wb = {pk2(yb[0], yb[1]), pk2(yb[2], yb[3]), pk2(yb[4], yb[5]), pk2(yb[6], yb[7])};
+      *reinterpret_cast<u32x4*>(qls + (8 + pr - (NDQ - NQL)) * 1024) = wa; *reinterpret_cast<u32x4*>(qls + (10 + pr - (NDQ - NQL)) * 1024) = wb; }
+  } else {
 #pragma unroll
   for (int d0 = NDQ - NQL; d0 < NDQ; ++d0) *reinterpret_cast<bf16x8*>(qls + (d0 - (NDQ - NQL)) * 1024) = *reinterpret_cast<const bf16x8*>(Qw + d0 * 16);
+  }
   const int sr = tid >> 4, sc = (tid & 15) * 8, vst0 = v_st(sr, sc), vst1 = v_st(32 + sr, sc);
   const int sr8 = tid >> 3, sc8 = (tid & 7) * 8;
   const int vb0 = (int)(uintptr_t)V_lds + v_rd_base(lane);
@@ -419,7 +439,7 @@
     for (int r = 0; r < 16; ++r) { const int orow = crow(r, hi); float v[4]; float ss = 0.f;
 #pragma unroll
       for (int d0 = 0; d0 < 4; ++d0) { v[d0] = Tw[orow * 128 + d0 * 32 + r32] - lam * (o[d0][r] * rli[r]); ss += v[d0] * v[d0]; }
-      ss += __shfl_xor(ss, 1); ss += __shfl_xor(ss, 2); ss += __shfl_xor(ss, 4); ss += __shfl_xor(ss, 8); ss += __shfl_xor(ss, 16);
+      ss += swz_xor<1>(ss); ss += swz_xor<2>(ss); ss += swz_xor<4>(ss); ss += swz_xor<8>(ss); ss += swz_xor<16>(ss);
       const float rs = rsqrtf(ss * (1.0f / 128.0f) + EPS);
 #pragma unroll
       for (int d0 = 0; d0 < 4; ++d0) Ow[(long)orow * ldo + d0 * 32 + r32] = (bf16_t)f2bf(v[d0] * rs * sg[d0]); }
@@ -431,6 +451,154 @@
 #undef RESC
 #undef BIASADD
 #undef NEGM_UPD
+}
+
+template <int M>
+__device__ __forceinline__ void qkt_map(f32x16& p0, f32x16& p1, const char* Ks, const char* qls, int r32, int hi) {
+  p0 = f32x16{}; p1 = f32x16{};
+#pragma unroll
+  for (int d0 = 0; d0 < 4; ++d0) { const int cb = (M * 64 + d0 * 16 + hi * 8) * 2;
+    bf16x8 b0 = *reinterpret_cast<const bf16x8*>(Ks + r32 * 256 + (cb ^ ((r32 & 7) << 4)));
+    bf16x8 b1 = *reinterpret_cast<const bf16x8*>(Ks + (32 + r32) * 256 + (cb ^ ((r32 & 7) << 4)));
+    bf16x8 q = *reinterpret_cast<const bf16x8*>(qls + (M * 4 + d0) * 1024);
+    p0 = __builtin_amdgcn_mfma_f32_32x32x16_bf16(b0, q, p0, 0, 0, 0);
+    p1 = __builtin_amdgcn_mfma_f32_32x32x16_bf16(b1, q, p1, 0, 0, 0);
+    if (d0 == 1) SBAR(); }
+}
+__device__ __forceinline__ void softmax_tile(f32x16& p0, f32x16& p1, float& m, float& l, float& alpha, float cb, bf16x8& pa0, bf16x8& pa1, bf16x8& pa2, bf16x8& pa3) {
+  float pmax = p0[0];
+#pragma unroll
+  for (int r = 1; r < 16; ++r) pmax = fmaxf(pmax, p0[r]);
+#pragma unroll
+  for (int r = 0; r < 16; ++r) pmax = fmaxf(pmax, p1[r]);
+  { auto rr = __builtin_amdgcn_permlane32_swap(__float_as_uint(pmax), __float_as_uint(pmax), false, false);
+    pmax = fmaxf(__uint_as_float(rr[0]), __uint_as_float(rr[1])); }
+  pmax += cb;
+  float mn;
+  if (__builtin_expect(__all(pmax - m <= THR2), 1)) { mn = m; alpha = 1.f; }
+  else { mn = fmaxf(m, pmax); alpha = __builtin_amdgcn_exp2f(m - mn); m = mn; }
+  const float off = cb - mn;
+#pragma unroll
+  for (int r = 0; r < 16; ++r) p0[r] = __builtin_amdgcn_exp2f(p0[r] + off);
+#pragma unroll
+  for (int r = 0; r < 16; ++r) p1[r] = __builtin_amdgcn_exp2f(p1[r] + off);
+  float ps = 0;
+#pragma unroll
+  for (int r = 0; r < 16; ++r) ps += p0[r];
+#pragma unroll
+  for (int r = 0; r < 16; ++r) ps += p1[r];
+  { auto rr = __builtin_amdgcn_permlane32_swap(__float_as_uint(ps), __float_as_uint(ps), false, false);
+    ps = __uint_as_float(rr[0]) + __uint_as_float(rr[1]); }
+  l = l * alpha + ps;
+#define PK4(P, BASE, OUT) do { unsigned a0 = cvtpk(P[BASE + 0], P[BASE + 1]), a1 = cvtpk(P[BASE + 2], P[BASE + 3]);   \
+    unsigned b0 = cvtpk(P[BASE + 4], P[BASE + 5]), b1 = cvtpk(P[BASE + 6], P[BASE + 7]);                              \
+    auto r0 = __builtin_amdgcn_permlane32_swap(a0, b0, false, false); auto r1 = __builtin_amdgcn_permlane32_swap(a1, b1, false, false); \
+    u32x4 w = {r0[0], r1[0], r0[1], r1[1]}; OUT = *reinterpret_cast<bf16x8*>(&w); } while (0)
+  PK4(p0, 0, pa0); PK4(p0, 8, pa1); PK4(p1, 0, pa2); PK4(p1, 8, pa3);
+#undef PK4
+}
+template <int D0> __device__ __forceinline__ void pv2_one(f32x16& oa, f32x16& ob, int vb, bf16x8 pa0, bf16x8 pa1, bf16x8 pa2, bf16x8 pa3, bf16x8 pb0, bf16x8 pb1, bf16x8 pb2, bf16x8 pb3) {
+  const s16x4 l0 = tr_read<v_rd_off(D0, 0, 0)>(vb), h0 = tr_read<v_rd_off(D0, 0, 1)>(vb), l1 = tr_read<v_rd_off(D0, 1, 0)>(vb), h1 = tr_read<v_rd_off(D0, 1, 1)>(vb);
+  const s16x4 l2 = tr_read<v_rd_off(D0, 2, 0)>(vb), h2 = tr_read<v_rd_off(D0, 2, 1)>(vb), l3 = tr_read<v_rd_off(D0, 3, 0)>(vb), h3 = tr_read<v_rd_off(D0, 3, 1)>(vb);
+  asm volatile("s_waitcnt lgkmcnt(0)" ::: "memory"); SBAR();
+#define PK(L, H) (bf16x8){L[0], L[1], L[2], L[3], H[0], H[1], H[2], H[3]}
+  const bf16x8 v0 = PK(l0, h0), v1 = PK(l1, h1), v2 = PK(l2, h2), v3 = PK(l3, h3);
+  oa = __builtin_amdgcn_mfma_f32_32x32x16_bf16(pa0, v0, oa, 0, 0, 0);
+  ob = __builtin_amdgcn_mfma_f32_32x32x16_bf16(pb0, v0, ob, 0, 0, 0);
+  oa = __builtin_amdgcn_mfma_f32_32x32x16_bf16(pa1, v1, oa, 0, 0, 0);
+  ob = __builtin_amdgcn_mfma_f32_32x32x16_bf16(pb1, v1, ob, 0, 0, 0);
+  oa = __builtin_amdgcn_mfma_f32_32x32x16_bf16(pa2, v2, oa, 0, 0, 0);
+  ob = __builtin_amdgcn_mfma_f32_32x32x16_bf16(pb2, v2, ob, 0, 0, 0);
+  oa = __builtin_amdgcn_mfma_f32_32x32x16_bf16(pa3, v3, oa, 0, 0, 0);
+  ob = __builtin_amdgcn_mfma_f32_32x32x16_bf16(pb3, v3, ob, 0, 0, 0);
+#undef PK
+}
+__device__ __forceinline__ void attn_unit_A2(const bf16_t* __restrict__ Qb, int ldq, const bf16_t* __restrict__ Kh, int ldk, const bf16_t* __restrict__ Vh, int ldv, int nkeys, int q0,
+                                             const float* __restrict__ tblg, float cb_lo, float cb_hi, bf16_t* __restrict__ Obf, int ldo, float lam, const float* __restrict__ subln, float post, char* lds, const int wave0) {
+  constexpr int ROWB = 256, SHM_K = 64 * ROWB;
+  int tid_ = wave0 * 64 + lane_id_v();
+  const int tid = tid_, wid = tid >> 6, lane = tid & 63, r32 = lane & 31, hi = lane >> 5;
+  char* V_lds = lds; char* K_lds = lds + LDS_K_OFF;
+  float* ws = (float*)(lds + LDS_WS_OFF) + wid * 64; float* sl0 = ws; float* sl1 = ws + 32;
+  float* tbl_l = (float*)(lds + LDS_TBL_OFF);
+  char* qls = lds + LDS_Q_OFF + wid * 8192 + lane * 16;
+  __syncthreads();
+  for (int i = tid; i < TBLN; i += 512) tbl_l[i] = tblg[i];
+  { const bf16_t* Qw = Qb + (long)(wid * QBLK + r32) * ldq + hi * 8;
+#pragma unroll
+    for (int i = 0; i < 8; ++i) *reinterpret_cast<bf16x8*>(qls + i * 1024) = *reinterpret_cast<const bf16x8*>(Qw + i * 16); }
+  float m0 = -1e30f, m1 = -1e30f, l0 = 0.f, l1 = 0.f; f32x16 oa[4] = {}, ob[4] = {};
+  const int sr = tid >> 4, sc = (tid & 15) * 8, vst0 = v_st(sr, sc), vst1 = v_st(32 + sr, sc);
+  const int vb0 = (int)(uintptr_t)V_lds + v_rd_base(lane);
+  const int qlane = q0 + wid * QBLK + r32;
+  bf16x8 vs0, vs1, ks0, ks1;
+#define KSWZ(row, colB) ((row) * ROWB + ((colB) ^ (((row) & 7) << 4)))
+#define SLOAD2(k0) do { vs0 = *reinterpret_cast<const bf16x8*>(&Vh[(long)((k0) + sr) * ldv + sc]); vs1 = *reinterpret_cast<const bf16x8*>(&Vh[(long)((k0) + 32 + sr) * ldv + sc]); \
+    ks0 = *reinterpret_cast<const bf16x8*>(&Kh[(long)((k0) + sr) * ldk + sc]); ks1 = *reinterpret_cast<const bf16x8*>(&Kh[(long)((k0) + 32 + sr) * ldk + sc]); } while (0)
+#define SWRITE2(b) do { *(bf16x8*)(V_lds + (b) * SHM_V + vst0) = vs0; *(bf16x8*)(V_lds + (b) * SHM_V + vst1) = vs1; \
+    *(bf16x8*)(K_lds + (b) * SHM_K + KSWZ(sr, sc * 2)) = ks0; *(bf16x8*)(K_lds + (b) * SHM_K + KSWZ(32 + sr, sc * 2)) = ks1; } while (0)
+#define RESC2(O, SL, a) do { if (__any((a) < 1.f)) { if (hi == 0) SL[r32] = (a); asm volatile("s_waitcnt lgkmcnt(0)" ::: "memory"); \
+    _Pragma("unroll") for (int d = 0; d < 4; ++d) _Pragma("unroll") for (int r = 0; r < 16; ++r) O[d][r] *= SL[crow(r, hi)]; } } while (0)
+  const int NT = nkeys / KVBLK;
+  SLOAD2(0); asm volatile("s_waitcnt vmcnt(0)" ::: "memory"); SWRITE2(0); __syncthreads();
+  for (int j = 0; j < NT; ++j) {
+    const int b = j & 1, kt0 = j * KVBLK;
+    const int dlo_ = kt0 - q0 - 255, dhi_ = kt0 + 63 - q0;
+    float cb = 0.f; const bool nearb = !(dlo_ >= 1024) && !(dhi_ <= -1024);
+    if (dlo_ >= 1024) cb = cb_hi; else if (dhi_ <= -1024) cb = cb_lo;
+    const float* tb_ = tbl_l + (kt0 - qlane + TOFF + 4 * hi);
+    f32x16 s0, s1; bf16x8 pa0, pa1, pa2, pa3; float al0, al1;
+    const int vb = vb0 + b * (int)SHM_V;
+    qkt_map<0>(s0, s1, K_lds + b * SHM_K, qls, r32, hi);
+    SBAR();
+    if (nearb) {
+#pragma unroll
+      for (int r = 0; r < 8; ++r) { s0[r] += tb_[(r & 3) + 8 * (r >> 2)]; s1[r] += tb_[32 + (r & 3) + 8 * (r >> 2)]; }
+      SBAR();
+#pragma unroll
+      for (int r = 8; r < 16; ++r) { s0[r] += tb_[(r & 3) + 8 * (r >> 2)]; s1[r] += tb_[32 + (r & 3) + 8 * (r >> 2)]; } }
+    SBAR();
+    softmax_tile(s0, s1, m0, l0, al0, cb, pa0, pa1, pa2, pa3);
+    RESC2(oa, sl0, al0);
+    SBAR();
+    pv_d0(oa, vb, pa0, pa1, pa2, pa3);
+    SBAR();
+    qkt_map<1>(s0, s1, K_lds + b * SHM_K, qls, r32, hi);
+    SBAR();
+    if (nearb) {
+#pragma unroll
+      for (int r = 0; r < 8; ++r) { s0[r] += tb_[(r & 3) + 8 * (r >> 2)]; s1[r] += tb_[32 + (r & 3) + 8 * (r >> 2)]; }
+      SBAR();
+#pragma unroll
+      for (int r = 8; r < 16; ++r) { s0[r] += tb_[(r & 3) + 8 * (r >> 2)]; s1[r] += tb_[32 + (r & 3) + 8 * (r >> 2)]; } }
+    SBAR();
+    softmax_tile(s0, s1, m1, l1, al1, cb, pa0, pa1, pa2, pa3);
+    RESC2(ob, sl1, al1);
+    SBAR();
+    if (j + 1 < NT) SLOAD2(kt0 + KVBLK);
+    SBAR();
+    pv_d0(ob, vb, pa0, pa1, pa2, pa3);
+    if (j + 1 < NT) { asm volatile("s_waitcnt vmcnt(0)" ::: "memory"); SWRITE2(b ^ 1); }
+    __syncthreads();
+  }
+  const int lane_e = lane_id_v(), r32e = lane_e & 31, hie = lane_e >> 5;
+  if (hie == 0) { sl0[r32e] = l0; sl1[r32e] = l1; } asm volatile("s_waitcnt lgkmcnt(0)" ::: "memory");
+  bf16_t* Ow = Obf + (long)(wid * QBLK) * ldo;
+  float sg[4];
+#pragma unroll
+  for (int d0 = 0; d0 < 4; ++d0) sg[d0] = subln[d0 * 32 + r32e] * post;
+#pragma unroll
+  for (int r = 0; r < 16; ++r) { const int orow = crow(r, hie); const float ra = __builtin_amdgcn_rcpf(sl0[orow]), rb = lam * __builtin_amdgcn_rcpf(sl1[orow]); float v[4]; float ss = 0.f;
+#pragma unroll
+    for (int d0 = 0; d0 < 4; ++d0) { v[d0] = oa[d0][r] * ra - ob[d0][r] * rb; ss += v[d0] * v[d0]; }
+    ss += swz_xor<1>(ss); ss += swz_xor<2>(ss); ss += swz_xor<4>(ss); ss += swz_xor<8>(ss); ss += swz_xor<16>(ss);
+    const float rs = rsqrtf(ss * (1.0f / 128.0f) + EPS);
+#pragma unroll
+    for (int d0 = 0; d0 < 4; ++d0) Ow[(long)orow * ldo + d0 * 32 + r32e] = (bf16_t)f2bf(v[d0] * rs * sg[d0]); }
+#undef KSWZ
+#undef SLOAD2
+#undef SWRITE2
+#undef RESC2
 }
 }
 
@@ -515,7 +683,7 @@
     float ss = 0.f;
 #pragma unroll
     for (int i = 0; i < 8; ++i) ss += v[i] * v[i];
-    ss += __shfl_xor(ss, 1); ss += __shfl_xor(ss, 2); ss += __shfl_xor(ss, 4); ss += __shfl_xor(ss, 8);
+    ss += swz_xor<1>(ss); ss += swz_xor<2>(ss); ss += swz_xor<4>(ss); ss += swz_xor<8>(ss);
     const float rs = rsqrtf(ss * (1.0f / 128.0f) + EPS);
 #pragma unroll
     for (int s = 0; s < 4; ++s) { v[2 * s] *= rs * oscale * g[32 * s + 2 * t]; v[2 * s + 1] *= rs * oscale * g[32 * s + 2 * t + 1]; }
@@ -534,6 +702,7 @@
 __global__ void __launch_bounds__(512, 2) mega_fwd(Args args) {
     extern __shared__ __attribute__((aligned(16))) unsigned char lds[];
     const int G = gridDim.x, bid = blockIdx.x, NGW = G * 8;
+    const int wave0 = __builtin_amdgcn_readfirstlane((int)threadIdx.x >> 6);
     typedef const __attribute__((address_space(4))) Args* KArgP;
     LAS unsigned char* ldsl = (LAS unsigned char*)lds;
 #define x_in (kap->in[0])
@@ -578,7 +747,7 @@
 
     const int lo = args.ph_lo, hi_ph = args.ph_hi; int ph = 0;
 #define PH_BEGIN if (ph >= lo && ph < hi_ph) { KArgP kap = (KArgP)__builtin_amdgcn_kernarg_segment_ptr(); asm volatile("" : "+s"(kap)); \
-    int tid_ = threadIdx.x; asm volatile("" : "+v"(tid_)); const int tid = tid_, lane = tid & 63, wave = __builtin_amdgcn_readfirstlane(tid >> 6), gw = bid * 8 + wave; (void)lane; (void)gw;
+    int tid_ = wave0 * 64 + lane_id_v(); const int tid = tid_, lane = tid & 63, wave = __builtin_amdgcn_readfirstlane(tid >> 6), gw = bid * 8 + wave; (void)lane; (void)gw;
 #define PH_END } if (ph >= lo && ph + 1 < hi_ph) { cg::this_grid().sync(); } ++ph;
 
     PH_BEGIN
@@ -614,7 +783,7 @@
         PH_BEGIN
         if PHON(1) for (int rep_ = 0; rep_ < MK_DUP_GEMM; ++rep_) { pg8::Gemm g{H, (const bf16_t*)(wl + W_IN), S, LDP, DM}; pg8::StaticOrder So; So.init(S, LDP, G, bid);
           pg8::EpiBf16 E{PROJ, LDP};
-          pg8::gemm_phase<pg8::EpiBf16, pg8::StaticOrder, true, true>(ldsl, g, So, E); }
+          pg8::gemm_phase<pg8::EpiBf16, pg8::StaticOrder, true, true>(ldsl, g, So, E, wave0); }
         PH_END
         PH_BEGIN
         if PHON(2) for (int row = gw; row < S; row += NGW) {
@@ -647,46 +816,35 @@
         PH_BEGIN
         if PHON(3) { pg8::Gemm g{CQN, (const bf16_t*)(wl + W_UQ), S, 768, 512}; pg8::StaticOrder So; So.init(S, 768, G, bid);
           pg8::EpiBf16 E{QB, 768};
-          pg8::gemm_phase<pg8::EpiBf16, pg8::StaticOrder, true, true>(ldsl, g, So, E); }
+          pg8::gemm_phase<pg8::EpiBf16, pg8::StaticOrder, true, true>(ldsl, g, So, E, wave0); }
         if PHON(4) { pg8::Gemm g{CKVN, (const bf16_t*)(wl + W_UKV), S, 1024, 256}; pg8::StaticOrder So; So.init(S, 1024, G, bid);
           pg8::EpiBf16 E{KVB, 1024};
-          pg8::gemm_phase<pg8::EpiBf16, pg8::StaticOrder, true, true>(ldsl, g, So, E); }
-        PH_END
-        PH_BEGIN
-        if PHON(5) for (int row = gw; row < S; row += NGW) {
-#pragma unroll
-            for (int e = 0; e < 2; ++e) { const int p = lane + 64 * e, hd = p >> 5, i = p & 31; bf16_t* q = QB + (size_t)row * 768 + hd * 192 + 128 + i;
-                const float x1 = bf2f(q[0]), x2 = bf2f(q[32]); const float c = COS[row * 32 + i], s = SIN[row * 32 + i];
-                q[0] = (bf16_t)f2bf(x1 * c - x2 * s); q[32] = (bf16_t)f2bf(x2 * c + x1 * s); }
-        }
+          pg8::gemm_phase<pg8::EpiBf16, pg8::StaticOrder, true, true>(ldsl, g, So, E, wave0); }
         PH_END
         PH_BEGIN
         for (int rep_ = 0; rep_ < MK_DUP_ATT; ++rep_) {
             const float lam = PAR[l], lam_init = PAR[4 + l];
             const float L2E = 1.4426950408889634f;
             if PHON(6) for (int u = bid; u < 256; u += G) { const int xq = u & 7, hd = xq & 3, qb = (u >> 3) + 32 * (xq >> 2), q0 = qb * 256;
-                { const float sc = 0.125f; float* tmpu = TMP + (size_t)u * 256 * 128;
-                  const float cb_lo = rel_bias[15 * 8 + hd] * L2E, cb_hi = rel_bias[31 * 8 + hd] * L2E;
-                  att::attn_unit<4, 1, 1, 1>(PROJ + (size_t)q0 * LDP + C_AQ + hd * 128, LDP, PROJ + C_AK + hd * 128, LDP, nullptr, 0, PROJ + C_AV + hd * 128, LDP,
-                                           0, S, q0, TBLA + hd * TBLN, cb_lo, cb_hi, nullptr, 0, tmpu, 0.f, nullptr, 0.f, (char*)lds);
-                  att::attn_unit<4, 1, 2, 1>(PROJ + (size_t)q0 * LDP + C_AQ + hd * 128 + 64, LDP, PROJ + C_AK + hd * 128 + 64, LDP, nullptr, 0, PROJ + C_AV + hd * 128, LDP,
-                                           0, S, q0, TBLA + hd * TBLN, cb_lo, cb_hi, MIX + (size_t)q0 * DM + hd * 128, DM, tmpu, lam, diff_subln + l * 128, 1.0f - lam_init, (char*)lds); }
+                { const float cb_lo = rel_bias[15 * 8 + hd] * L2E, cb_hi = rel_bias[31 * 8 + hd] * L2E;
+                  att::attn_unit_A2(PROJ + (size_t)q0 * LDP + C_AQ + hd * 128, LDP, PROJ + C_AK + hd * 128, LDP, PROJ + C_AV + hd * 128, LDP, S, q0,
+                                    TBLA + hd * TBLN, cb_lo, cb_hi, MIX + (size_t)q0 * DM + hd * 128, DM, lam, diff_subln + l * 128, 1.0f - lam_init, (char*)lds, wave0); }
             }
             if PHON(7) for (int u = bid; u < 256; u += G) { const int xq = u & 7, hd = xq & 3, qb = (u >> 3) + 32 * (xq >> 2), q0 = qb * 256;
                 { const float sc = 0.07216878364870322f;
-                  att::attn_unit<12, 0, 0, 1, 8>(QB + (size_t)q0 * 768 + hd * 192, 768, KVB + hd * 256, 1024, KPE, 64, KVB + hd * 256 + 128, 1024,
-                                            0, S, q0, nullptr, 0.f, 0.f, MIX + (size_t)q0 * DM + 512 + hd * 128, DM, nullptr, 0.f, nullptr, 0.f, (char*)lds); }
+                  att::attn_unit<12, 0, 0, 1, 8, 1>(QB + (size_t)q0 * 768 + hd * 192, 768, KVB + hd * 256, 1024, KPE, 64, KVB + hd * 256 + 128, 1024,
+                                            0, S, q0, nullptr, 0.f, 0.f, MIX + (size_t)q0 * DM + 512 + hd * 128, DM, nullptr, 0.f, nullptr, 0.f, (char*)lds, wave0, COS, SIN); }
             }
             if PHON(8) for (int u = bid; u < 256; u += G) { const int xq = u & 7, hd = xq & 3, qb = (u >> 3) + 32 * (xq >> 2), q0 = qb * 256;
                 { const float sc = 0.08838834764831845f;
                   att::attn_unit<8, 0, 0, 1>(QC + (size_t)q0 * 512 + hd * 128, 512, KC + (hd >> 1) * 128, 256, nullptr, 0, PROJ + C_CV + (hd >> 1) * 128, LDP,
-                                           0, S, q0, nullptr, 0.f, 0.f, MIX + (size_t)q0 * DM + 1024 + hd * 128, DM, nullptr, 0.f, nullptr, 0.f, (char*)lds); }
+                                           0, S, q0, nullptr, 0.f, 0.f, MIX + (size_t)q0 * DM + 1024 + hd * 128, DM, nullptr, 0.f, nullptr, 0.f, (char*)lds, wave0); }
             }
             if PHON(9) for (int u = bid; u < 256; u += G) { const int xq = u & 7, hd = xq & 3, qb = (u >> 3) + 32 * (xq >> 2), q0 = qb * 256;
                 { const float sc = 0.08838834764831845f;
                   const int kb = q0 - 1024 < 0 ? 0 : q0 - 1024, ke = q0 + 256 + 1024 > S ? S : q0 + 256 + 1024;
                   att::attn_unit<8, 1, 0, 1>(PROJ + (size_t)q0 * LDP + C_DQ + hd * 128, LDP, PROJ + C_DK + hd * 128, LDP, nullptr, 0, PROJ + C_DV + hd * 128, LDP,
-                                           kb, ke - kb, q0, TBLD + hd * TBLN, 0.f, 0.f, MIX + (size_t)q0 * DM + 1536 + hd * 128, DM, nullptr, 0.f, nullptr, 0.f, (char*)lds); }
+                                           kb, ke - kb, q0, TBLD + hd * TBLN, 0.f, 0.f, MIX + (size_t)q0 * DM + 1536 + hd * 128, DM, nullptr, 0.f, nullptr, 0.f, (char*)lds, wave0); }
             }
             __syncthreads();
         }
@@ -694,7 +852,7 @@
         PH_BEGIN
         if PHON(10) for (int rep_ = 0; rep_ < MK_DUP_GEMM; ++rep_) { pg8::Gemm g{MIX, (const bf16_t*)(wl + W_OUT), S, DM, DM}; pg8::StaticOrder So; So.init(S, DM, G, bid);
           pg8::EpiBf16 E{Y, DM};
-          pg8::gemm_phase<pg8::EpiBf16, pg8::StaticOrder, true, true>(ldsl, g, So, E); }
+          pg8::gemm_phase<pg8::EpiBf16, pg8::StaticOrder, true, true>(ldsl, g, So, E, wave0); }
         PH_END
         PH_BEGIN
         if PHON(11) { int row = gw;
@@ -704,12 +862,12 @@
         PH_BEGIN
         if PHON(12) for (int rep_ = 0; rep_ < MK_DUP_GEMM; ++rep_) { pg8::Gemm g{H, (const bf16_t*)(wl + W_GU), S, NGU, DM}; pg8::StaticOrder So; So.init(S, NGU, G, bid);
           pg8::EpiSwiGLU E{HID, FF};
-          pg8::gemm_phase<pg8::EpiSwiGLU, pg8::StaticOrder, true, true>(ldsl, g, So, E); }
+          pg8::gemm_phase<pg8::EpiSwiGLU, pg8::StaticOrder, true, true>(ldsl, g, So, E, wave0); }
         PH_END
         PH_BEGIN
         if PHON(13) for (int rep_ = 0; rep_ < MK_DUP_GEMM; ++rep_) { pg8::Gemm g{HID, (const bf16_t*)(wl + W_D), S, DM, FF}; pg8::StaticOrder So; So.init(S, DM, G, bid);
           pg8::EpiBf16 E{Y, DM};
-          pg8::gemm_phase<pg8::EpiBf16, pg8::StaticOrder, true, true>(ldsl, g, So, E); }
+          pg8::gemm_phase<pg8::EpiBf16, pg8::StaticOrder, true, true>(ldsl, g, So, E, wave0); }
         PH_END
         PH_BEGIN
         if PHON(14) { int row = gw; const float* gnext = (l + 1 < DEPTH) ? norm_mix_pre + (l + 1) * DM : nullptr;
@@ -760,7 +918,7 @@
 #undef TMP
 #undef wl
 
-constexpr int N_PHASES = 1 + DEPTH * 10;
+constexpr int N_PHASES = 1 + DEPTH * 9;
 
 extern "C" void kernel_launch(void* const* d_in, const int* in_sizes, int n_in, void* d_out, int out_size, void* d_ws, size_t ws_size, hipStream_t stream) {
     static int grid = 0;
```

Result: no change. 16.11 ms (-1.0%).
